# Kernel tuning notes

Measured on AMD Instinct MI355X. Metric: run time of the kernel, lower is better.

## Reference

```python
"""Hybrid streaming-encoder block (1 layer): Conformer-style macaron SwiGLU pair around a
Hymba-style parallel-head-group token mixer that combines RetNet multi-scale retention and
GLA gated linear attention, both in chunk-causal chunkwise-recurrent form (chunk = 64 frames).

Inputs:  x (BATCH, SEQ, D_MODEL) float32 plus per-layer parameters stacked on a leading DEPTH axis.
Output:  (BATCH, SEQ, D_MODEL).
"""
import jax, jax.numpy as jnp
from jax import lax
import numpy as np

D_MODEL = 1024
BATCH = 4
SEQ = 4096
DEPTH = 1

CHUNK = 64
RMS_EPS = 1e-6
ROPE_BASE = 10000.0
RET_HEADS = 4
RET_V = D_MODEL // 2
RET_QK = RET_V // 2
GLA_HEADS = 4
GLA_V = D_MODEL - RET_V
GLA_QK = GLA_V // 2
GLA_GATE_RANK = 16
GLA_GATE_NORM = 16.0
MIX_WIDTH = RET_V + GLA_V
IN_SIZES = (RET_QK, RET_QK, RET_V, RET_V, GLA_QK, GLA_QK, GLA_V, GLA_V, GLA_GATE_RANK)
IN_WIDTH = sum(IN_SIZES)
D_FF = ((8 * D_MODEL // 3 + 127) // 128) * 128


def rms_norm(x, g):
    xf = x.astype(jnp.float32)
    y = xf * lax.rsqrt(jnp.mean(xf * xf, axis=-1, keepdims=True) + RMS_EPS)
    return (y * g.astype(jnp.float32)).astype(x.dtype)


def swiglu(h, w_gate, w_up, w_down):
    return (jax.nn.silu(h @ w_gate) * (h @ w_up)) @ w_down


def split_heads(t, n_heads):
    b, t_len, w = t.shape
    return t.reshape(b, t_len, n_heads, w // n_heads).transpose(0, 2, 1, 3)


def merge_heads(t):
    b, h, t_len, d = t.shape
    return t.transpose(0, 2, 1, 3).reshape(b, t_len, h * d)


def rotary(t, pos):
    dk = t.shape[-1]
    half = dk // 2
    inv = ROPE_BASE ** (-jnp.arange(half, dtype=jnp.float32) * 2.0 / dk)
    ang = pos[:, None] * inv[None, :]
    cos, sin = jnp.cos(ang), jnp.sin(ang)
    t1, t2 = t[..., :half], t[..., half:]
    return jnp.concatenate([t1 * cos - t2 * sin, t1 * sin + t2 * cos], axis=-1)


def head_rms(o):
    return o * lax.rsqrt(jnp.mean(o * o, axis=-1, keepdims=True) + RMS_EPS)


def chunk_decay_attention(q, k, v, log_a):
    """Chunk-causal decayed linear attention.
    q, k: (B, H, T, dk); v: (B, H, T, dv); log_a: (b, H, T, dk or 1), log decay <= 0.
    Frame i reads key j of its own chunk with decay exp(-|Bc_i - Bc_j|) (product of the
    per-step decays between them) and all earlier chunks through the recurrent state
    S_t = diag(a_t) S_{t-1} + k_t^T v_t. Returns (B, H, T, dv) float32."""
    bsz, n_h, t_len, dk = q.shape
    n_chunks = t_len // CHUNK
    per_key = log_a.shape[-1] != 1
    qf, kf, vf = (z.astype(jnp.float32) for z in (q, k, v))
    la = log_a.astype(jnp.float32)

    def to_chunks(z):
        return z.reshape(z.shape[0], z.shape[1], n_chunks, CHUNK, z.shape[-1]).transpose(2, 0, 1, 3, 4)

    b_cum = jnp.cumsum(to_chunks(la), axis=3)
    xs = (to_chunks(qf), to_chunks(kf), to_chunks(vf), b_cum)

    def step(state, inp):
        q_c, k_c, v_c, b_c = inp
        decay = jnp.exp(-jnp.abs(b_c[..., :, None, :] - b_c[..., None, :, :]))
        if per_key:
            scores = jnp.einsum('bhik,bhjk,bhijk->bhij', q_c, k_c, decay)
        else:
            scores = jnp.einsum('bhik,bhjk->bhij', q_c, k_c) * decay[..., 0]
        out = (jnp.einsum('bhij,bhjv->bhiv', scores, v_c)
               + jnp.einsum('bhik,bhkv->bhiv', q_c * jnp.exp(b_c), state))
        b_last = b_c[..., -1:, :]
        state = (jnp.exp(b_last[..., 0, :])[..., None] * state
                 + jnp.einsum('bhjk,bhjv->bhkv', k_c * jnp.exp(b_last - b_c), v_c))
        return state, out

    s0 = jnp.zeros((bsz, n_h, dk, v.shape[-1]), jnp.float32)
    _, outs = lax.scan(step, s0, xs)
    return outs.transpose(1, 2, 0, 3, 4).reshape(bsz, n_h, t_len, v.shape[-1])


def hybrid_mixer(h, w_in, ret_norm_g, gla_w_a2, gla_b_a, gla_norm_g, w_out):
    t_len = h.shape[1]
    pos = jnp.arange(t_len, dtype=jnp.float32)
    proj = h @ w_in
    offsets = [int(o) for o in np.cumsum(IN_SIZES)[:-1]]
    (r_q, r_k, r_v, r_g, g_q, g_k, g_v, g_g, g_low) = jnp.split(proj, offsets, axis=-1)

    rdk = RET_QK // RET_HEADS
    rq = rotary(split_heads(r_q, RET_HEADS), pos)
    rk = rotary(split_heads(r_k, RET_HEADS), pos) * (rdk ** -0.5)
    rv = split_heads(r_v, RET_HEADS)
    log_gamma = jnp.log(1.0 - 2.0 ** (-5.0 - jnp.arange(RET_HEADS, dtype=jnp.float32)))
    ret_log_a = jnp.broadcast_to(log_gamma[None, :, None, None], (1, RET_HEADS, t_len, 1))
    o_ret = head_rms(chunk_decay_attention(rq, rk, rv, ret_log_a))
    o_ret = (merge_heads(o_ret) * ret_norm_g.astype(jnp.float32)).astype(h.dtype) * jax.nn.silu(r_g)

    gdk = GLA_QK // GLA_HEADS
    gq = split_heads(g_q, GLA_HEADS) * (gdk ** -0.5)
    gk = split_heads(g_k, GLA_HEADS)
    gv = split_heads(g_v, GLA_HEADS)
    gate_logit = (g_low @ gla_w_a2 + gla_b_a).astype(jnp.float32)
    gla_log_a = split_heads(jax.nn.log_sigmoid(gate_logit) / GLA_GATE_NORM, GLA_HEADS)
    o_gla = head_rms(chunk_decay_attention(gq, gk, gv, gla_log_a))
    o_gla = (merge_heads(o_gla) * gla_norm_g.astype(jnp.float32)).astype(h.dtype) * jax.nn.silu(g_g)

    return jnp.concatenate([o_ret, o_gla], axis=-1) @ w_out


def setup_inputs(seed: int = 0) -> dict:
    key = jax.random.key(seed)
    ks = jax.random.split(key, 20)
    f32 = jnp.float32

    def nrm(k, shape, fan_in):
        return jax.random.normal(k, shape, f32) * (fan_in ** -0.5)

    def gain(k, shape):
        return 1.0 + 0.02 * jax.random.normal(k, shape, f32)

    return {
        "x": jax.random.normal(ks[0], (BATCH, SEQ, D_MODEL), f32),
        "ffn1_norm_g": gain(ks[1], (DEPTH, D_MODEL)),
        "ffn1_w_gate": nrm(ks[2], (DEPTH, D_MODEL, D_FF), D_MODEL),
        "ffn1_w_up": nrm(ks[3], (DEPTH, D_MODEL, D_FF), D_MODEL),
        "ffn1_w_down": nrm(ks[4], (DEPTH, D_FF, D_MODEL), D_FF),
        "mix_norm_g": gain(ks[5], (DEPTH, D_MODEL)),
        "w_in": nrm(ks[6], (DEPTH, D_MODEL, IN_WIDTH), D_MODEL),
        "ret_norm_g": gain(ks[7], (DEPTH, RET_V)),
        "gla_w_a2": nrm(ks[8], (DEPTH, GLA_GATE_RANK, GLA_QK), GLA_GATE_RANK),
        "gla_b_a": 0.1 * jax.random.normal(ks[9], (DEPTH, GLA_QK), f32),
        "gla_norm_g": gain(ks[10], (DEPTH, GLA_V)),
        "w_out": nrm(ks[11], (DEPTH, MIX_WIDTH, D_MODEL), MIX_WIDTH),
        "ffn2_norm_g": gain(ks[12], (DEPTH, D_MODEL)),
        "ffn2_w_gate": nrm(ks[13], (DEPTH, D_MODEL, D_FF), D_MODEL),
        "ffn2_w_up": nrm(ks[14], (DEPTH, D_MODEL, D_FF), D_MODEL),
        "ffn2_w_down": nrm(ks[15], (DEPTH, D_FF, D_MODEL), D_FF),
        "final_norm_g": gain(ks[16], (D_MODEL,)),
    }


def reference(x, ffn1_norm_g, ffn1_w_gate, ffn1_w_up, ffn1_w_down, mix_norm_g, w_in,
              ret_norm_g, gla_w_a2, gla_b_a, gla_norm_g, w_out, ffn2_norm_g,
              ffn2_w_gate, ffn2_w_up, ffn2_w_down, final_norm_g):
    for l in range(DEPTH):
        x = x + 0.5 * swiglu(rms_norm(x, ffn1_norm_g[l]), ffn1_w_gate[l], ffn1_w_up[l], ffn1_w_down[l])
        x = x + hybrid_mixer(rms_norm(x, mix_norm_g[l]), w_in[l], ret_norm_g[l], gla_w_a2[l],
                             gla_b_a[l], gla_norm_g[l], w_out[l])
        x = x + 0.5 * swiglu(rms_norm(x, ffn2_norm_g[l]), ffn2_w_gate[l], ffn2_w_up[l], ffn2_w_down[l])
    return rms_norm(x, final_norm_g)
```

## Files before the change

kernel.hip:

```cpp
#include <hip/hip_runtime.h>
#include <cstdio>
#include <cstdint>
#include <hip/hip_cooperative_groups.h>
namespace pg8 {
#define PG8_LAS __attribute__((address_space(3)))
typedef unsigned short bf16_t;
typedef short bf16x8 __attribute__((ext_vector_type(8)));
typedef float f32x4 __attribute__((ext_vector_type(4)));
typedef unsigned u32x4 __attribute__((ext_vector_type(4)));
constexpr int BM = 256, BK = 64, HALF = 128, HTB = HALF * BK * 2  , STAGE_BYTES = 8 * HTB, NXCD = 8, WGM = 8;

__host__ __device__ __forceinline__ int lds_byte(int r, int c) { const int st = (r >> 4) * 2 + (c >> 5), rr = r & 15, cc = c & 31, ob = rr * 64 + cc * 2; return st * 1024 + (ob ^ (((ob >> 9) & 1) << 5)); }
__host__ __device__ __forceinline__ void stage_rc(int b, int& R, int& C) { const int st = b / 1024, sb = b % 1024, swz = sb ^ (((sb >> 9) & 1) << 5); R = (st >> 1) * 16 + swz / 64; C = (st & 1) * 32 + (swz % 64) / 2; }
__host__ __device__ __forceinline__ int perm32(int rho) { const int n = rho >> 4, i = rho & 15; return 8 * (i >> 2) + 4 * n + (i & 3); }

struct Unit { int pm, pn; };
struct Gemm { const bf16_t* A; const bf16_t* Bt; int M, N, K; };

struct StaticOrder {
    int nM, nN, nwg, G, c;
    __host__ __device__ void init(int M, int N, int G_, int c_) { nM = M / BM; nN = N / BM; nwg = nM * nN; G = G_; c = c_; }
    __host__ __device__ bool next(int i, Unit& u) const {
        const long L = (long)i * G + c; if (L >= nwg) return false;
        int wgid = (int)L; { const int q = nwg / NXCD, r = nwg % NXCD, xcd = wgid % NXCD, off = wgid / NXCD; wgid = (xcd < r ? xcd * (q + 1) : r * (q + 1) + (xcd - r) * q) + off; }
        const int nig = WGM * nN, gid = wgid / nig, fm = gid * WGM, gsz = (nM - fm) < WGM ? (nM - fm) : WGM;
        u.pm = fm + ((wgid % nig) % gsz); u.pn = (wgid % nig) / gsz; return true;
    }
    __device__ __forceinline__ void a_ready(const Unit&) const {}
    __device__ __forceinline__ void done(const Unit&) const {}
};

__device__ __forceinline__ unsigned cvt_pk_bf16(float lo, float hi) { unsigned r; asm volatile("v_cvt_pk_bf16_f32 %0, %1, %2" : "=v"(r) : "v"(lo), "v"(hi)); return r; }
typedef float f32x2 __attribute__((ext_vector_type(2)));
__device__ __forceinline__ f32x2 gelu_pk(f32x2 v) {
    const f32x2 av = __builtin_elementwise_abs(v), d = av * 0.2316418882f + 1.0f;
    f32x2 t; t.x = __builtin_amdgcn_rcpf(d.x); t.y = __builtin_amdgcn_rcpf(d.y);
    f32x2 q = t * 0.5307027145f + (-0.7265760135f); q = q * t + 0.7107068705f; q = q * t + (-0.142248368f); q = q * t + 0.127414796f; q = q * t;
    const f32x2 s = (v * v) * (-0.72134752044f);
    f32x2 e; e.x = __builtin_amdgcn_exp2f(s.x); e.y = __builtin_amdgcn_exp2f(s.y);
    const f32x2 m = v * (q * e), r = v - m;
    f32x2 o; o.x = v.x < 0.f ? m.x : r.x; o.y = v.y < 0.f ? m.y : r.y; return o;
}

template <int ACT  > struct EpiBf16 {
    static constexpr bool PERM = true, AFTER_DRAIN = false; static_assert(ACT == 0 || ACT == 1, "EpiBf16: ACT is 0 (none) or 1 (gelu_pk)");
    bf16_t* O; int ldc; const float* bias; int split_cols; size_t split_stride; float scale0;
    __device__ __forceinline__ void operator()(const f32x4 (&acc)[2][2][4][2], const Unit& u, int wr, int wc, int fr, int fq) const {
        const int row0 = u.pm * BM + wr * 64 + fr; int colt = u.pn * BM; bf16_t* base = O;
        float sc = 1.f; if (split_cols) { const int t = colt / split_cols; base += (size_t)t * split_stride; colt -= t * split_cols; if (t == 0) sc = scale0; }
        const int col0 = colt + wc * 32 + 8 * fq, bcol0 = u.pn * BM + wc * 32 + 8 * fq;
        f32x4 bv[2][2];
#pragma unroll
        for (int bj = 0; bj < 2; ++bj)
#pragma unroll
            for (int n = 0; n < 2; ++n) bv[bj][n] = bias ? *(const f32x4*)(bias + bcol0 + bj * HALF + 4 * n) : (f32x4){0.f, 0.f, 0.f, 0.f};
#pragma unroll
        for (int ai = 0; ai < 2; ++ai)
#pragma unroll
            for (int m = 0; m < 4; ++m) { bf16_t* rowp = base + (size_t)(row0 + ai * HALF + m * 16) * ldc + col0;
#pragma unroll
                for (int bj = 0; bj < 2; ++bj) { f32x4 v0 = acc[ai][bj][m][0] + bv[bj][0], v1 = acc[ai][bj][m][1] + bv[bj][1];
                    if (ACT == 1) { f32x2 a = gelu_pk((f32x2){v0[0], v0[1]}), b = gelu_pk((f32x2){v0[2], v0[3]}), c = gelu_pk((f32x2){v1[0], v1[1]}), d = gelu_pk((f32x2){v1[2], v1[3]});
                        v0 = (f32x4){a.x, a.y, b.x, b.y}; v1 = (f32x4){c.x, c.y, d.x, d.y}; }
                    v0 = v0 * sc; v1 = v1 * sc; u32x4 w; w.x = cvt_pk_bf16(v0[0], v0[1]); w.y = cvt_pk_bf16(v0[2], v0[3]); w.z = cvt_pk_bf16(v1[0], v1[1]); w.w = cvt_pk_bf16(v1[2], v1[3]);
                    *(u32x4*)(rowp + bj * HALF) = w; } }
    }
};
template <class Epi, class Sched, bool ALIGN_EPI = false, bool SP2 = false>
__device__ __forceinline__ void gemm_phase(PG8_LAS unsigned char* lds, const Gemm g, const Sched& S, const Epi& E) {
    const int tid = threadIdx.x, wid = __builtin_amdgcn_readfirstlane(tid >> 6), lane = tid & 63, wr = wid >> 2, wc = wid & 3, fr = lane & 15, fq = lane >> 4;
    const int K = g.K, nt = K / BK;
    unsigned voffA[2], voffB[2];
#pragma unroll
    for (int i = 0; i < 2; ++i) { int R, C; stage_rc(tid * 16 + i * 8192, R, C); const int Rb = Epi::PERM ? ((R & ~31) + perm32(R & 31)) : R;
        voffA[i] = (unsigned)(R * K + C) * 2u; voffB[i] = (unsigned)(Rb * K + C) * 2u; }
    const size_t kstep = (size_t)(BK * 2);
    const size_t hstep = (size_t)HALF * K * 2;
    const size_t tstep = 2 * hstep;
    const unsigned ldsw = (unsigned)wid * 1024u;
    const int aoff = lds_byte(wr * 64 + fr, fq * 8), boff = lds_byte(wc * 32 + fr, fq * 8);
#define PG8_SA(b, h) (((b) * 2 + (h)) * HTB)
#define PG8_SB(b, h) ((4 + (b) * 2 + (h)) * HTB)
#define PG8_STAGE(bufoff, gbase, voff) do { _Pragma("unroll") for (int _i = 0; _i < 2; ++_i) \
        __builtin_amdgcn_global_load_lds((const unsigned*)((const char*)(gbase) + (voff)[_i]), (PG8_LAS unsigned*)(lds + (bufoff) + ldsw + _i * 8192), 16, 0, 0); } while (0)
#define PG8_LDA(dst, b, h) do { _Pragma("unroll") for (int m = 0; m < 4; ++m) _Pragma("unroll") for (int k = 0; k < 2; ++k) dst[m][k] = *(const PG8_LAS bf16x8*)(lds + PG8_SA(b, h) + aoff + m * 2048 + k * 1024); } while (0)
#define PG8_LDB(dst, b, h) do { _Pragma("unroll") for (int n = 0; n < 2; ++n) _Pragma("unroll") for (int k = 0; k < 2; ++k) dst[n][k] = *(const PG8_LAS bf16x8*)(lds + PG8_SB(b, h) + boff + n * 2048 + k * 1024); } while (0)
#define PG8_MMA(ai, bj, At, Bt) do { __builtin_amdgcn_s_setprio(1); _Pragma("unroll") for (int m = 0; m < 4; ++m) _Pragma("unroll") for (int n = 0; n < 2; ++n) _Pragma("unroll") for (int k = 0; k < 2; ++k) \
        acc[ai][bj][m][n] = __builtin_amdgcn_mfma_f32_16x16x32_bf16(Bt[n][k], At[m][k], acc[ai][bj][m][n], 0, 0, 0); __builtin_amdgcn_s_setprio(0); } while (0)
#define PG8_WAIT_V(n) asm volatile("s_waitcnt vmcnt(" #n ")" ::: "memory")
#define PG8_WAIT_L(n) asm volatile("s_waitcnt lgkmcnt(" #n ")" ::: "memory")
#define PG8_BAR __builtin_amdgcn_s_barrier()
#define PG8_SCHED __builtin_amdgcn_sched_barrier(0)
    Unit cur, nxt; int ui = 0;
    if (!S.next(0, cur)) return;
    f32x4 acc[2][2][4][2];
#pragma unroll
    for (int a = 0; a < 2; ++a)
#pragma unroll
        for (int b = 0; b < 2; ++b)
#pragma unroll
            for (int m = 0; m < 4; ++m)
#pragma unroll
                for (int n = 0; n < 2; ++n) acc[a][b][m][n] = (f32x4){0.f, 0.f, 0.f, 0.f};
    bf16x8 At[4][2], B0[2][2], B1[2][2];
    const char* cA = (const char*)g.A + (size_t)cur.pm * tstep; const char* cB = (const char*)g.Bt + (size_t)cur.pn * tstep;
    S.a_ready(cur);
    if constexpr (SP2) {
        PG8_STAGE(PG8_SB(0, 0), cB, voffB); PG8_STAGE(PG8_SB(0, 1), cB + hstep, voffB); PG8_STAGE(PG8_SA(0, 0), cA, voffA); PG8_STAGE(PG8_SA(0, 1), cA + hstep, voffA);
        if (wr == 1) PG8_BAR;
        PG8_WAIT_V(2); PG8_BAR;
        PG8_STAGE(PG8_SB(1, 0), cB + kstep, voffB); PG8_STAGE(PG8_SA(1, 0), cA + kstep, voffA); PG8_STAGE(PG8_SB(1, 1), cB + hstep + kstep, voffB);
        PG8_WAIT_V(6); PG8_BAR;
    } else {
        PG8_STAGE(PG8_SB(0, 0), cB, voffB); PG8_STAGE(PG8_SA(0, 0), cA, voffA); PG8_STAGE(PG8_SB(0, 1), cB + hstep, voffB); PG8_STAGE(PG8_SA(0, 1), cA + hstep, voffA);
        if (wr == 1) PG8_BAR;
        PG8_WAIT_V(4); PG8_BAR;
        PG8_STAGE(PG8_SB(1, 0), cB + kstep, voffB); PG8_STAGE(PG8_SA(1, 0), cA + kstep, voffA); PG8_STAGE(PG8_SB(1, 1), cB + hstep + kstep, voffB);
        PG8_WAIT_V(6); PG8_BAR;
    }
    for (;;) {
        const bool has_next = S.next(ui + 1, nxt);
        const char* nA = has_next ? (const char*)g.A + (size_t)nxt.pm * tstep : cA; const char* nB = has_next ? (const char*)g.Bt + (size_t)nxt.pn * tstep : cB;
        for (int t = 0; t < nt; t += 2) {
            const bool last = (t == nt - 2);
            const char* a1 = cA + (size_t)(t + 1) * kstep;
            const char* a2 = last ? nA : cA + (size_t)(t + 2) * kstep; const char* b2 = last ? nB : cB + (size_t)(t + 2) * kstep;
            const char* a3 = a2 + kstep; const char* b3 = b2 + kstep;
            if (last && has_next) S.a_ready(nxt);
            if constexpr (SP2) {
            PG8_LDB(B0, 0, 0); PG8_LDB(B1, 0, 1); PG8_SCHED; PG8_LDA(At, 0, 0); PG8_STAGE(PG8_SA(1, 1), a1 + hstep, voffA);
            PG8_WAIT_V(8); PG8_WAIT_L(0); PG8_BAR; PG8_MMA(0, 0, At, B0); PG8_MMA(0, 1, At, B1); PG8_BAR; PG8_SCHED;
            PG8_LDA(At, 0, 1); PG8_STAGE(PG8_SB(0, 0), b2, voffB); PG8_STAGE(PG8_SB(0, 1), b2 + hstep, voffB); PG8_STAGE(PG8_SA(0, 0), a2, voffA);
            PG8_WAIT_V(8); PG8_WAIT_L(0); PG8_BAR; PG8_MMA(1, 0, At, B0); PG8_MMA(1, 1, At, B1); PG8_BAR; PG8_SCHED;
            PG8_LDB(B0, 1, 0); PG8_LDB(B1, 1, 1); PG8_SCHED; PG8_LDA(At, 1, 0); PG8_STAGE(PG8_SA(0, 1), a2 + hstep, voffA);
            PG8_WAIT_V(8); PG8_WAIT_L(0); PG8_BAR; PG8_MMA(0, 0, At, B0); PG8_MMA(0, 1, At, B1); PG8_BAR; PG8_SCHED;
            PG8_LDA(At, 1, 1); PG8_STAGE(PG8_SB(1, 0), b3, voffB); PG8_STAGE(PG8_SB(1, 1), b3 + hstep, voffB); PG8_STAGE(PG8_SA(1, 0), a3, voffA);
            PG8_WAIT_V(8); PG8_WAIT_L(0); PG8_BAR; PG8_MMA(1, 0, At, B0); PG8_MMA(1, 1, At, B1); PG8_BAR; PG8_SCHED;
            } else {
            PG8_LDB(B0, 0, 0); PG8_SCHED; PG8_LDA(At, 0, 0); PG8_STAGE(PG8_SA(1, 1), a1 + hstep, voffA);
            PG8_WAIT_L(8); PG8_BAR; PG8_WAIT_L(0); PG8_MMA(0, 0, At, B0); PG8_BAR; PG8_SCHED;
            PG8_LDB(B1, 0, 1); PG8_STAGE(PG8_SB(0, 0), b2, voffB);
            PG8_BAR; PG8_WAIT_L(0); PG8_MMA(0, 1, At, B1); PG8_BAR;
            PG8_LDA(At, 0, 1); PG8_STAGE(PG8_SA(0, 0), a2, voffA);
            PG8_BAR; PG8_WAIT_L(0); PG8_MMA(1, 0, At, B0); PG8_BAR; PG8_SCHED;
            PG8_STAGE(PG8_SB(0, 1), b2 + hstep, voffB);
            PG8_WAIT_V(6); PG8_BAR; PG8_MMA(1, 1, At, B1); PG8_BAR;
            PG8_LDB(B0, 1, 0); PG8_SCHED; PG8_LDA(At, 1, 0); PG8_STAGE(PG8_SA(0, 1), a2 + hstep, voffA);
            PG8_WAIT_L(8); PG8_BAR; PG8_WAIT_L(0); PG8_MMA(0, 0, At, B0); PG8_BAR; PG8_SCHED;
            PG8_LDB(B1, 1, 1); PG8_STAGE(PG8_SB(1, 0), b3, voffB);
            PG8_BAR; PG8_WAIT_L(0); PG8_MMA(0, 1, At, B1); PG8_BAR;
            PG8_LDA(At, 1, 1); PG8_STAGE(PG8_SA(1, 0), a3, voffA);
            PG8_BAR; PG8_WAIT_L(0); PG8_MMA(1, 0, At, B0); PG8_BAR; PG8_SCHED;
            PG8_STAGE(PG8_SB(1, 1), b3 + hstep, voffB);
            PG8_WAIT_V(6); PG8_BAR; PG8_MMA(1, 1, At, B1); PG8_BAR;
            }
        }
        if constexpr (ALIGN_EPI) { if (wr == 0) PG8_BAR; }
        if constexpr (!Epi::AFTER_DRAIN) { E(acc, cur, wr, wc, fr, fq); S.done(cur); }
        if (!has_next) break;
#pragma unroll
        for (int a = 0; a < 2; ++a)
#pragma unroll
            for (int b = 0; b < 2; ++b)
#pragma unroll
                for (int m = 0; m < 4; ++m)
#pragma unroll
                    for (int n = 0; n < 2; ++n) acc[a][b][m][n] = (f32x4){0.f, 0.f, 0.f, 0.f};
        cur = nxt; cA = nA; cB = nB; ++ui;
        if constexpr (ALIGN_EPI) { if (wr == 1) PG8_BAR; }
    }
    PG8_WAIT_V(0);
    if constexpr (!ALIGN_EPI) { if (wr == 0) PG8_BAR; }
    PG8_BAR;
    if constexpr (Epi::AFTER_DRAIN) { E.fused(acc, cur, wr, wc, fr, fq, lds, wid, lane); S.done(cur); }
#undef PG8_SA
#undef PG8_SB
#undef PG8_STAGE
#undef PG8_LDA
#undef PG8_LDB
#undef PG8_MMA
#undef PG8_WAIT_V
#undef PG8_WAIT_L
#undef PG8_BAR
#undef PG8_SCHED
}
}

#ifndef PG8_SP2
#define PG8_SP2 true
#endif
#ifndef PG8_ALIGN
#define PG8_ALIGN true
#endif
namespace cg = cooperative_groups;
#define GAS __attribute__((address_space(1)))
#define LAS __attribute__((address_space(3)))
typedef unsigned short bf16;
typedef unsigned v4u __attribute__((ext_vector_type(4)));
typedef unsigned v2u __attribute__((ext_vector_type(2)));
typedef float f32x4 __attribute__((ext_vector_type(4)));
typedef float f32x2v __attribute__((ext_vector_type(2)));
typedef short bf16x8 __attribute__((ext_vector_type(8)));

constexpr int NWAVES = 8, NTHR = 512;
constexpr int BATCH = 4, T = 4096, D = 1024, M = BATCH * T, FF = 2816, NGU = 2 * FF, INW = 3088, LDP = 3328, CH = 64, NCH = T / CH;
constexpr int NUNITS = BATCH * 8 * NCH;
constexpr float RMS_EPS = 1e-6f;
constexpr size_t MiB = 1u << 20;
constexpr size_t WS_WGU1 = 0, WS_WD1 = 11 * MiB, WS_WIN = 33 * MiB / 2, WS_WOUT = 23 * MiB, WS_WGU2 = 25 * MiB, WS_WD2 = 36 * MiB;
constexpr size_t WS_TAB = 42 * MiB, WS_DEC = 43 * MiB, WS_H = 46 * MiB, WS_ST = WS_H, WS_PROJ = 78 * MiB, WS_ACT = WS_PROJ, WS_KV = 182 * MiB, WS_O = WS_KV, WS_END = 246 * MiB;
static_assert(WS_WD1 + (size_t)D * FF * 2 <= WS_WIN && WS_WIN + (size_t)LDP * D * 2 <= WS_WOUT && WS_WD2 + (size_t)D * FF * 2 <= WS_TAB, "ws map");
static_assert(WS_PROJ + (size_t)M * LDP * 2 <= WS_KV && WS_KV + (size_t)NUNITS * 8192 * 4 <= WS_END, "ws map");
constexpr size_t WS_CTL = 44 * MiB, CTL_BYTES = 16384;
constexpr int LDS_BYTES = 147456, MISC_OFF = 131072 + 64;
constexpr int PB = 144;
constexpr int L_QP = 0, L_QM = 9216, L_KP = 18432, L_KM = 27648, L_QE = 36864, L_VT = 46080, L_PS = 64512, L_BS = 73728, L_LOW = 90368, L_TOT = 94464, L_RED = 96512, L_KDT = 0;

__device__ __forceinline__ unsigned pk2(float lo, float hi) { return pg8::cvt_pk_bf16(lo, hi); }
__device__ __forceinline__ float bf2f(unsigned h) { return __builtin_bit_cast(float, h << 16); }
__device__ __forceinline__ float bflo(unsigned w) { return __builtin_bit_cast(float, w << 16); }
__device__ __forceinline__ float bfhi(unsigned w) { return __builtin_bit_cast(float, w & 0xffff0000u); }
__device__ __forceinline__ float wave_sum(float v) {
#pragma unroll
    for (int o = 1; o < 64; o <<= 1) v += __shfl_xor(v, o);
    return v;
}
__device__ __forceinline__ float silu_f(float g) { return g * __builtin_amdgcn_rcpf(1.0f + __expf(-g)); }

#define XB_TMO      128
#define XB_XCNT(j)  (256  + 64 * (j))
#define XB_XSUB(j)  (1280 + 64 * (j))
#define XB_XGEN(j)  (2304 + 64 * (j))
#define XB_TOP      3328
#define XB_TOPGEN   3392
#define XCD_BAR_WORDS 3456
#define XB_SPIN_CAP (1u << 18)

__device__ __forceinline__ unsigned xb_ld(unsigned* p)              { return __hip_atomic_load(p, __ATOMIC_RELAXED, __HIP_MEMORY_SCOPE_AGENT); }
__device__ __forceinline__ unsigned xb_add(unsigned* p, unsigned v) { return __hip_atomic_fetch_add(p, v, __ATOMIC_RELAXED, __HIP_MEMORY_SCOPE_AGENT); }
__device__ __forceinline__ unsigned xb_xcc_id() { return (unsigned)__builtin_amdgcn_s_getreg((3 << 11) | 20) & 0xFu; }
#define XB_SPIN(cond, bar) do { unsigned _sp = 0; while (cond) { __builtin_amdgcn_s_sleep(1); \
    if ((++_sp & 255u) == 0u) { if (xb_ld(&(bar)[XB_TMO])) break; if (_sp > XB_SPIN_CAP) { atomicAdd(&(bar)[XB_TMO], 1u); break; } } } } while (0)

struct XcdBarrier {
    unsigned* bar; unsigned x;
    volatile LAS unsigned* st;
};

__device__ __forceinline__ XcdBarrier xcd_barrier_post(unsigned* bar, volatile LAS unsigned* st) {
    XcdBarrier b; b.bar = bar; b.x = xb_xcc_id(); b.st = st;
    if (threadIdx.x == 0) (void)xb_add(&bar[XB_XCNT(b.x)], 1u);
    return b;
}
__device__ __forceinline__ void xcd_barrier_complete(unsigned* bar, unsigned x, unsigned& nloc, unsigned& nx) {
    const unsigned G = gridDim.x * gridDim.y * gridDim.z;
    unsigned sum, cnt, mine, sp = 0u;
    for (;;) {
        sum = 0u; cnt = 0u; mine = 0u;
#pragma unroll
        for (unsigned j = 0; j < 16; ++j) { const unsigned c = xb_ld(&bar[XB_XCNT(j)]); sum += c; cnt += (c > 0u) ? 1u : 0u; mine = (j == x) ? c : mine; }
        if (sum == G) break;
        __builtin_amdgcn_s_sleep(1);
        if ((++sp & 255u) == 0u) { if (xb_ld(&bar[XB_TMO])) break; if (sp > XB_SPIN_CAP) { atomicAdd(&bar[XB_TMO], 1u); break; } }
    }
    nloc = mine > 0u ? mine : 1u; nx = cnt > 0u ? cnt : 1u;
}

__device__ __forceinline__ void xcd_barrier(const XcdBarrier& b) {
    asm volatile("s_waitcnt vmcnt(0)" ::: "memory");
    __syncthreads();
    if (threadIdx.x == 0) {
        unsigned* bar = b.bar;
        __builtin_amdgcn_s_waitcnt(0);
        unsigned nloc = b.st[0], nx = b.st[1];
        if (nloc == 0u) { xcd_barrier_complete(bar, b.x, nloc, nx); b.st[0] = nloc; b.st[1] = nx; }
        const unsigned old = xb_add(&bar[XB_XSUB(b.x)], 1u);
        const unsigned gen = old / nloc;
        if (old + 1u == (gen + 1u) * nloc) {
            __builtin_amdgcn_fence(__ATOMIC_RELEASE, "agent");
            asm volatile("s_waitcnt vmcnt(0)" ::: "memory");
            const unsigned og = xb_add(&bar[XB_TOP], 1u);
            const unsigned tg = og / nx;
            if (og + 1u == (tg + 1u) * nx) xb_add(&bar[XB_TOPGEN], 1u);
            else XB_SPIN(xb_ld(&bar[XB_TOPGEN]) == tg, bar);
            __builtin_amdgcn_fence(__ATOMIC_ACQUIRE, "agent");
            xb_add(&bar[XB_XGEN(b.x)], 1u);
            asm volatile("s_waitcnt vmcnt(0)" ::: "memory");
        } else {
            XB_SPIN(xb_ld(&bar[XB_XGEN(b.x)]) == gen, bar);
            __builtin_amdgcn_fence(__ATOMIC_ACQUIRE, "agent");
            asm volatile("s_waitcnt vmcnt(0)" ::: "memory");
        }
    }
    __syncthreads();
}

struct EpiSwiGLU {
    static constexpr bool PERM = true, AFTER_DRAIN = false;
    bf16* O; int ldc;
    __device__ __forceinline__ void operator()(const pg8::f32x4 (&acc)[2][2][4][2], const pg8::Unit& u, int wr, int wc, int fr, int fq) const {
        const int row0 = u.pm * 256 + wr * 64 + fr, col0 = u.pn * 128 + wc * 32 + 8 * fq;
#pragma unroll
        for (int ai = 0; ai < 2; ++ai)
#pragma unroll
            for (int m = 0; m < 4; ++m) {
                bf16* rowp = O + (size_t)(row0 + ai * 128 + m * 16) * ldc + col0;
                const pg8::f32x4 g0 = acc[ai][0][m][0], g1 = acc[ai][0][m][1], u0 = acc[ai][1][m][0], u1 = acc[ai][1][m][1];
                v4u w;
                w.x = pk2(silu_f(g0[0]) * u0[0], silu_f(g0[1]) * u0[1]); w.y = pk2(silu_f(g0[2]) * u0[2], silu_f(g0[3]) * u0[3]);
                w.z = pk2(silu_f(g1[0]) * u1[0], silu_f(g1[1]) * u1[1]); w.w = pk2(silu_f(g1[2]) * u1[2], silu_f(g1[3]) * u1[3]);
                *(v4u*)rowp = w;
            }
    }
};
struct EpiResid {
    static constexpr bool PERM = false, AFTER_DRAIN = false;
    const float* base; float* out; int ldc; float scale;
    __device__ __forceinline__ void operator()(const pg8::f32x4 (&acc)[2][2][4][2], const pg8::Unit& u, int wr, int wc, int fr, int fq) const {
        const int col0 = u.pn * 256 + wc * 32 + 4 * fq;
#pragma unroll
        for (int ai = 0; ai < 2; ++ai)
#pragma unroll
            for (int m = 0; m < 4; ++m) {
                const size_t off = (size_t)(u.pm * 256 + ai * 128 + wr * 64 + m * 16 + fr) * ldc + col0;
#pragma unroll
                for (int bj = 0; bj < 2; ++bj)
#pragma unroll
                    for (int n = 0; n < 2; ++n) {
                        const pg8::f32x4 bs = *(const pg8::f32x4*)(base + off + bj * 128 + n * 16);
                        *(pg8::f32x4*)(out + off + bj * 128 + n * 16) = bs + acc[ai][bj][m][n] * scale;
                    }
                asm volatile("" ::: "memory");
            }
    }
};

__device__ __forceinline__ void transpose_item(const float* W, int K, int N, bf16* WT, int nblk, int mode, LAS float* scr, int item, int lane) {
    const int kb = item / nblk, nb = item % nblk, k0 = 64 * kb, n0 = 32 * nb;
    const int nn = n0 + (lane & 31); const bool ok = nn < N;
#pragma unroll 8
    for (int i = 0; i < 32; ++i) { const int kk = 2 * i + (lane >> 5); scr[kk * 33 + (lane & 31)] = ok ? W[(size_t)(k0 + kk) * N + nn] : 0.f; }
    asm volatile("s_waitcnt lgkmcnt(0)" ::: "memory");
    const int c = lane & 7;
    const int drow0 = mode == 0 ? n0 : (256 * (n0 >> 7) + (n0 & 127) + (mode == 2 ? 128 : 0));
#pragma unroll
    for (int j = 0; j < 4; ++j) { const int n = (lane >> 3) + 8 * j; const LAS float* s = scr + (8 * c) * 33 + n;
        v4u o; o.x = pk2(s[0 * 33], s[1 * 33]); o.y = pk2(s[2 * 33], s[3 * 33]); o.z = pk2(s[4 * 33], s[5 * 33]); o.w = pk2(s[6 * 33], s[7 * 33]);
        *(v4u*)(WT + (size_t)(drow0 + n) * K + k0 + 8 * c) = o; }
    asm volatile("s_waitcnt lgkmcnt(0)" ::: "memory");
}
__device__ __forceinline__ void norm_row_bf16(const float* xrow, const float* g, bf16* orow, int lane) {
    const f32x4* xr = (const f32x4*)xrow + lane; const f32x4* gr = (const f32x4*)g + lane;
    f32x4 v[4]; float s = 0.f;
#pragma unroll
    for (int j = 0; j < 4; ++j) { v[j] = xr[64 * j]; s += (v[j].x * v[j].x + v[j].y * v[j].y) + (v[j].z * v[j].z + v[j].w * v[j].w); }
    const float r = 1.0f / sqrtf(wave_sum(s) * (1.f / D) + RMS_EPS);
    v2u* o8 = (v2u*)orow + lane;
#pragma unroll
    for (int j = 0; j < 4; ++j) { const f32x4 gg = gr[64 * j]; v2u o; o.x = pk2(v[j].x * r * gg.x, v[j].y * r * gg.y); o.y = pk2(v[j].z * r * gg.z, v[j].w * r * gg.w); o8[64 * j] = o; }
}
__device__ __forceinline__ void norm_row_f32(float* xrow, const float* g, int lane) {
    f32x4* xr = (f32x4*)xrow + lane; const f32x4* gr = (const f32x4*)g + lane;
    f32x4 v[4]; float s = 0.f;
#pragma unroll
    for (int j = 0; j < 4; ++j) { v[j] = xr[64 * j]; s += (v[j].x * v[j].x + v[j].y * v[j].y) + (v[j].z * v[j].z + v[j].w * v[j].w); }
    const float r = 1.0f / sqrtf(wave_sum(s) * (1.f / D) + RMS_EPS);
#pragma unroll
    for (int j = 0; j < 4; ++j) { const f32x4 gg = gr[64 * j]; xr[64 * j] = (f32x4){v[j].x * r * gg.x, v[j].y * r * gg.y, v[j].z * r * gg.z, v[j].w * r * gg.w}; }
}

struct UnitInfo { int b, h8, n, h; bool gla; size_t m0; int qcol, kcol, vcol, gcol, ocol; };
__device__ __forceinline__ UnitInfo unit_info(int u) {
    UnitInfo I; I.n = u & 63; I.h8 = (u >> 6) & 7; I.b = u >> 9; I.gla = I.h8 >= 4; I.h = I.h8 & 3; I.m0 = (size_t)I.b * T + (size_t)I.n * CH;
    const int base = I.gla ? 1536 : 0;
    I.qcol = base + 64 * I.h; I.kcol = base + 256 + 64 * I.h; I.vcol = base + 512 + 128 * I.h; I.gcol = base + 1024 + 128 * I.h; I.ocol = (I.gla ? 512 : 0) + 128 * I.h;
    return I;
}
__device__ __forceinline__ void attn_compute_b(LAS unsigned char* lds, const UnitInfo& I, const bf16* proj, const float* w_a2, const float* b_a, int tid) {
    LAS float* BS = (LAS float*)(lds + L_BS); LAS float* LOW = (LAS float*)(lds + L_LOW); LAS float* TOT = (LAS float*)(lds + L_TOT);
    const int k = tid & 63, w = tid >> 6;
    if (I.gla) {
        { const int j = tid >> 3, r = (tid & 7) * 2; const unsigned v = *(const unsigned*)(proj + (I.m0 + j) * LDP + 3072 + r); LOW[j * 16 + r] = bflo(v); LOW[j * 16 + r + 1] = bfhi(v); }
        float wa[16];
#pragma unroll
        for (int r = 0; r < 16; ++r) wa[r] = w_a2[r * 256 + 64 * I.h + k];
        const float ba = b_a[64 * I.h + k];
        __syncthreads();
        float la[8]; float run = 0.f;
#pragma unroll
        for (int jj = 0; jj < 8; ++jj) {
            const LAS f32x4* lp = (const LAS f32x4*)(LOW + (8 * w + jj) * 16);
            float z = ba;
#pragma unroll
            for (int q = 0; q < 4; ++q) { const f32x4 l4 = lp[q]; z += l4.x * wa[4 * q] + l4.y * wa[4 * q + 1] + l4.z * wa[4 * q + 2] + l4.w * wa[4 * q + 3]; }
            const float ls = fminf(z, 0.f) - __logf(1.0f + __expf(-fabsf(z)));
            run += ls * 0.0625f; la[jj] = run;
        }
        TOT[w * 64 + k] = run;
        __syncthreads();
        float off = 0.f;
#pragma unroll
        for (int w2 = 0; w2 < 7; ++w2) off += (w2 < w) ? TOT[w2 * 64 + k] : 0.f;
#pragma unroll
        for (int jj = 0; jj < 8; ++jj) BS[(8 * w + jj) * 65 + k] = la[jj] + off;
    } else {
        const float lg = __logf(1.0f - exp2f(-5.0f - (float)I.h));
#pragma unroll
        for (int jj = 0; jj < 8; ++jj) BS[(8 * w + jj) * 65 + k] = (float)(8 * w + jj + 1) * lg;
    }
    __syncthreads();
}
__device__ __forceinline__ void load_qk8(const bf16* p, float (&lo)[4], float (&hi)[4]) {
    const v2u x = *(const v2u*)p, y = *(const v2u*)(p + 32);
    lo[0] = bflo(x.x); lo[1] = bfhi(x.x); lo[2] = bflo(x.y); lo[3] = bfhi(x.y);
    hi[0] = bflo(y.x); hi[1] = bfhi(y.x); hi[2] = bflo(y.y); hi[3] = bfhi(y.y);
}
__device__ __forceinline__ void rotary8(const float* tabp, float (&lo)[4], float (&hi)[4]) {
    const f32x4 t0 = ((const f32x4*)tabp)[0], t1 = ((const f32x4*)tabp)[1];
    const float c[4] = {t0.x, t0.z, t1.x, t1.z}, s[4] = {t0.y, t0.w, t1.y, t1.w};
#pragma unroll
    for (int e = 0; e < 4; ++e) { const float a = lo[e], b = hi[e]; lo[e] = a * c[e] - b * s[e]; hi[e] = a * s[e] + b * c[e]; }
}
__device__ __forceinline__ int swz_off(int row, int col) { return row * PB + ((((col >> 3) ^ (row >> 3)) & 7) << 4) + (col & 7) * 2; }
__device__ __forceinline__ void stage_vt(LAS unsigned char* lds, const UnitInfo& I, const bf16* proj, int tid) {
    const int c = tid & 15;
#pragma unroll
    for (int p = 0; p < 2; ++p) {
        const int j = (tid >> 4) + 32 * p;
        const v4u x = *(const v4u*)(proj + (I.m0 + j) * LDP + I.vcol + 8 * c);
        const unsigned xs[4] = {x.x, x.y, x.z, x.w};
#pragma unroll
        for (int e = 0; e < 8; ++e) { const unsigned short val = (unsigned short)((xs[e >> 1] >> (16 * (e & 1))) & 0xffffu);
            *(LAS unsigned short*)(lds + L_VT + swz_off(8 * c + e, j)) = val; }
    }
}
__device__ __forceinline__ bf16x8 frag_plain(LAS unsigned char* base, int t16, int kk, int lane) { const int row = 16 * t16 + (lane & 15); return *(const LAS bf16x8*)(base + row * PB + (32 * kk + 8 * (lane >> 4)) * 2); }
__device__ __forceinline__ bf16x8 frag_swz(LAS unsigned char* base, int t16, int kk, int lane) { const int row = 16 * t16 + (lane & 15); const int jc = 4 * kk + (lane >> 4); return *(const LAS bf16x8*)(base + row * PB + (((jc ^ (row >> 3)) & 7) << 4)); }
#define MFMA16(X, Y, C) __builtin_amdgcn_mfma_f32_16x16x32_bf16((X), (Y), (C), 0, 0, 0)

__device__ __forceinline__ void attn_pass_a(LAS unsigned char* lds, int u, const bf16* proj, const float* tab, const float* w_a2, const float* b_a, float* KV, float* DEC, int tid) {
    const UnitInfo I = unit_info(u); const int lane = tid & 63, w = tid >> 6;
    LAS float* BS = (LAS float*)(lds + L_BS);
    attn_compute_b(lds, I, proj, w_a2, b_a, tid);
    {
        const int j = tid >> 3, g = tid & 7;
        float klo[4], khi[4];
        load_qk8(proj + (I.m0 + j) * LDP + I.kcol + 4 * g, klo, khi);
        if (!I.gla) { rotary8(tab + ((size_t)(I.n * CH + j) * 32 + 4 * g) * 2, klo, khi);
#pragma unroll
            for (int e = 0; e < 4; ++e) { klo[e] *= 0.125f; khi[e] *= 0.125f; } }
#pragma unroll
        for (int e = 0; e < 4; ++e) {
            const int c0 = 4 * g + e, c1 = c0 + 32;
            const float d0 = __expf(BS[63 * 65 + c0] - BS[j * 65 + c0]), d1 = __expf(BS[63 * 65 + c1] - BS[j * 65 + c1]);
            *(LAS unsigned short*)(lds + L_KDT + swz_off(c0, j)) = (unsigned short)(pk2(klo[e] * d0, 0.f) & 0xffffu);
            *(LAS unsigned short*)(lds + L_KDT + swz_off(c1, j)) = (unsigned short)(pk2(khi[e] * d1, 0.f) & 0xffffu);
        }
        if (tid < 64) DEC[(size_t)u * 64 + tid] = __expf(BS[63 * 65 + tid]);
    }
    stage_vt(lds, I, proj, tid);
    __syncthreads();
    {
        const int vt = w; float* KVu = KV + (size_t)u * 8192;
#pragma unroll
        for (int kt = 0; kt < 4; ++kt) {
            f32x4 acc = {0.f, 0.f, 0.f, 0.f};
#pragma unroll
            for (int kk = 0; kk < 2; ++kk) acc = MFMA16(frag_swz(lds + L_VT, vt, kk, lane), frag_swz(lds + L_KDT, kt, kk, lane), acc);
            const int v0 = 16 * vt + 4 * (lane >> 4), k = 16 * kt + (lane & 15);
#pragma unroll
            for (int e = 0; e < 4; ++e) KVu[(v0 + e) * 64 + k] = acc[e];
        }
    }
}
__device__ __forceinline__ void attn_pass_c(LAS unsigned char* lds, int u, const bf16* proj, const float* tab, const float* w_a2, const float* b_a, const bf16* ST, const float* ng_ret, const float* ng_gla, bf16* O, int tid) {
    const UnitInfo I = unit_info(u); const int lane = tid & 63, w = tid >> 6;
    LAS float* BS = (LAS float*)(lds + L_BS); LAS float* RED = (LAS float*)(lds + L_RED);
    attn_compute_b(lds, I, proj, w_a2, b_a, tid);
    {
        const int j = tid >> 3, g = tid & 7;
        float qlo[4], qhi[4], klo[4], khi[4];
        load_qk8(proj + (I.m0 + j) * LDP + I.qcol + 4 * g, qlo, qhi);
        load_qk8(proj + (I.m0 + j) * LDP + I.kcol + 4 * g, klo, khi);
        if (!I.gla) { const float* tp = tab + ((size_t)(I.n * CH + j) * 32 + 4 * g) * 2; rotary8(tp, qlo, qhi); rotary8(tp, klo, khi);
#pragma unroll
            for (int e = 0; e < 4; ++e) { klo[e] *= 0.125f; khi[e] *= 0.125f; } }
        else {
#pragma unroll
            for (int e = 0; e < 4; ++e) { qlo[e] *= 0.125f; qhi[e] *= 0.125f; } }
        float qp[8], qm[8], kp[8], km[8], qe[8];
#pragma unroll
        for (int e = 0; e < 4; ++e) {
            const int c0 = 4 * g + e, c1 = c0 + 32;
            const float b0 = BS[j * 65 + c0], b1 = BS[j * 65 + c1], r0 = BS[32 * 65 + c0], r1 = BS[32 * 65 + c1];
            const float p0 = __expf(b0 - r0), m0 = __expf(r0 - b0), p1 = __expf(b1 - r1), m1 = __expf(r1 - b1), e0 = __expf(b0), e1 = __expf(b1);
            qp[e] = qlo[e] * p0; qm[e] = qlo[e] * m0; kp[e] = klo[e] * p0; km[e] = klo[e] * m0; qe[e] = qlo[e] * e0;
            qp[4 + e] = qhi[e] * p1; qm[4 + e] = qhi[e] * m1; kp[4 + e] = khi[e] * p1; km[4 + e] = khi[e] * m1; qe[4 + e] = qhi[e] * e1;
        }
        const int o0 = j * PB + 8 * g, o1 = o0 + 64;
#define ST8(OFF, A) do { *(LAS v2u*)(lds + (OFF) + o0) = (v2u){pk2(A[0], A[1]), pk2(A[2], A[3])}; *(LAS v2u*)(lds + (OFF) + o1) = (v2u){pk2(A[4], A[5]), pk2(A[6], A[7])}; } while (0)
        ST8(L_QP, qp); ST8(L_QM, qm); ST8(L_KP, kp); ST8(L_KM, km); ST8(L_QE, qe);
#undef ST8
    }
    stage_vt(lds, I, proj, tid);
    __syncthreads();
    {
        const int jt = w & 3;
#pragma unroll
        for (int ii = 0; ii < 2; ++ii) {
            const int it = (w >> 2) * 2 + ii;
            f32x4 lo = {0.f, 0.f, 0.f, 0.f}, hi = {0.f, 0.f, 0.f, 0.f};
#pragma unroll
            for (int kk = 0; kk < 2; ++kk) { lo = MFMA16(frag_plain(lds + L_KM, jt, kk, lane), frag_plain(lds + L_QP, it, kk, lane), lo);
                                             hi = MFMA16(frag_plain(lds + L_KP, jt, kk, lane), frag_plain(lds + L_QM, it, kk, lane), hi); }
            const int i = 16 * it + (lane & 15), j0 = 16 * jt + 4 * (lane >> 4);
            float s[4];
#pragma unroll
            for (int e = 0; e < 4; ++e) s[e] = (j0 + e <= i) ? lo[e] : hi[e];
            *(LAS v2u*)(lds + L_PS + i * PB + j0 * 2) = (v2u){pk2(s[0], s[1]), pk2(s[2], s[3])};
        }
    }
    __syncthreads();
    {
        const int it = w & 3, vh = w >> 2; const bf16* STu = ST + (size_t)u * 8192;
        f32x4 acc[4];
#pragma unroll
        for (int a = 0; a < 4; ++a) acc[a] = (f32x4){0.f, 0.f, 0.f, 0.f};
#pragma unroll
        for (int kk = 0; kk < 2; ++kk) {
            const bf16x8 y1 = frag_plain(lds + L_PS, it, kk, lane), y2 = frag_plain(lds + L_QE, it, kk, lane);
#pragma unroll
            for (int a = 0; a < 4; ++a) { const int vt = 4 * vh + a;
                const bf16x8 x2 = *(const bf16x8*)(STu + (16 * vt + (lane & 15)) * 64 + 32 * kk + 8 * (lane >> 4));
                acc[a] = MFMA16(frag_swz(lds + L_VT, vt, kk, lane), y1, acc[a]);
                acc[a] = MFMA16(x2, y2, acc[a]); }
        }
        float ss = 0.f;
#pragma unroll
        for (int a = 0; a < 4; ++a) ss += (acc[a].x * acc[a].x + acc[a].y * acc[a].y) + (acc[a].z * acc[a].z + acc[a].w * acc[a].w);
        ss += __shfl_xor(ss, 16); ss += __shfl_xor(ss, 32);
        const int i = 16 * it + (lane & 15);
        if ((lane >> 4) == 0) RED[i * 2 + vh] = ss;
        __syncthreads();
        const float r = 1.0f / sqrtf((RED[i * 2] + RED[i * 2 + 1]) * (1.f / 128.f) + RMS_EPS);
        const float* ng = (I.gla ? ng_gla : ng_ret) + 128 * I.h;
        const bf16* grow = proj + (I.m0 + i) * LDP + I.gcol; bf16* orow = O + (I.m0 + i) * D + I.ocol;
#pragma unroll
        for (int a = 0; a < 4; ++a) { const int v0 = 16 * (4 * vh + a) + 4 * (lane >> 4);
            const v2u gv = *(const v2u*)(grow + v0); const f32x4 g4 = *(const f32x4*)(ng + v0);
            const float o0 = acc[a].x * r * g4.x * silu_f(bflo(gv.x)), o1 = acc[a].y * r * g4.y * silu_f(bfhi(gv.x)), o2 = acc[a].z * r * g4.z * silu_f(bflo(gv.y)), o3 = acc[a].w * r * g4.w * silu_f(bfhi(gv.y));
            *(v2u*)(orow + v0) = (v2u){pk2(o0, o1), pk2(o2, o3)}; }
    }
}

struct Args { const float* in[17]; float* out; unsigned char* ws; int ph_lo, ph_hi; };
constexpr int N_PHASES = 13;
__global__ void __launch_bounds__(NTHR, 2) fwd_kernel(Args a) {
    extern __shared__ __attribute__((aligned(16))) unsigned char lds_raw[];
    LAS unsigned char* lds = (LAS unsigned char*)lds_raw;
    cg::grid_group grid = cg::this_grid();
    const int tid = threadIdx.x, lane = tid & 63, wave = __builtin_amdgcn_readfirstlane(tid >> 6);
    const int G = gridDim.x, bx = blockIdx.x;
    const int gw = bx * NWAVES + wave, NGW = G * NWAVES;
    const long gt = (long)bx * NTHR + tid, NGT = (long)G * NTHR;
    unsigned char* ws = a.ws;
    const float* x = a.in[0];
    const float *ffn1_g = a.in[1], *ffn1_wg = a.in[2], *ffn1_wu = a.in[3], *ffn1_wd = a.in[4], *mix_g = a.in[5], *w_in = a.in[6], *ret_ng = a.in[7], *w_a2 = a.in[8], *b_a = a.in[9],
                *gla_ng = a.in[10], *w_out = a.in[11], *ffn2_g = a.in[12], *ffn2_wg = a.in[13], *ffn2_wu = a.in[14], *ffn2_wd = a.in[15], *fin_g = a.in[16];
    float* out = a.out;
    bf16 *Wgu1 = (bf16*)(ws + WS_WGU1), *Wd1 = (bf16*)(ws + WS_WD1), *Win = (bf16*)(ws + WS_WIN), *Wout = (bf16*)(ws + WS_WOUT), *Wgu2 = (bf16*)(ws + WS_WGU2), *Wd2 = (bf16*)(ws + WS_WD2);
    float* TAB = (float*)(ws + WS_TAB); float* DEC = (float*)(ws + WS_DEC); bf16* H = (bf16*)(ws + WS_H); bf16* STb = (bf16*)(ws + WS_ST);
    bf16* PROJ = (bf16*)(ws + WS_PROJ); bf16* ACT = (bf16*)(ws + WS_ACT); float* KV = (float*)(ws + WS_KV); bf16* Ob = (bf16*)(ws + WS_O);
    const int lo = a.ph_lo, hi = a.ph_hi;
    if (tid < 16) ((LAS unsigned*)(lds + 131072))[tid + 0] = 0u;
    if (tid < 32) ((LAS unsigned*)(lds + 131072))[tid + 16] = 0u;
    __syncthreads();
    XcdBarrier bar = xcd_barrier_post((unsigned*)(ws + WS_CTL), (volatile LAS unsigned*)(lds + MISC_OFF));
    if (hi > 1000) grid.sync();
#define IN(k) (lo <= (k) && (k) < hi)
#define SEAM(k) do { if (IN(k) && IN((k) + 1)) xcd_barrier(bar); } while (0)

    if (IN(0)) {
        LAS float* scr = (LAS float*)(lds + wave * 16384);
        constexpr int I_G = (D / 64) * (FF / 32), I_D = (FF / 64) * (D / 32), I_IN = (D / 64) * 97, I_O = (D / 64) * (D / 32);
        constexpr int NITEMS = 6 * I_G + I_IN + I_O;
        static_assert(I_G == I_D, "items");
        for (int it = gw; it < NITEMS; it += NGW) {
            int r = it;
            if (r < I_G) { transpose_item(ffn1_wg, D, FF, Wgu1, FF / 32, 1, scr, r, lane); continue; } r -= I_G;
            if (r < I_G) { transpose_item(ffn1_wu, D, FF, Wgu1, FF / 32, 2, scr, r, lane); continue; } r -= I_G;
            if (r < I_D) { transpose_item(ffn1_wd, FF, D, Wd1, D / 32, 0, scr, r, lane); continue; } r -= I_D;
            if (r < I_G) { transpose_item(ffn2_wg, D, FF, Wgu2, FF / 32, 1, scr, r, lane); continue; } r -= I_G;
            if (r < I_G) { transpose_item(ffn2_wu, D, FF, Wgu2, FF / 32, 2, scr, r, lane); continue; } r -= I_G;
            if (r < I_D) { transpose_item(ffn2_wd, FF, D, Wd2, D / 32, 0, scr, r, lane); continue; } r -= I_D;
            if (r < I_IN) { transpose_item(w_in, D, INW, Win, 97, 0, scr, r, lane); continue; } r -= I_IN;
            transpose_item(w_out, D, D, Wout, D / 32, 0, scr, r, lane);
        }
        { v4u* z = (v4u*)(Win + (size_t)3104 * D); const long nz = (long)(LDP - 3104) * D * 2 / 16; for (long i = gt; i < nz; i += NGT) z[i] = (v4u){0u, 0u, 0u, 0u}; }
        for (long i = gt; i < (long)T * 32; i += NGT) { const int pos = (int)(i >> 5), f = (int)(i & 31);
            const float inv = powf(10000.0f, -(float)f * (1.0f / 32.0f)); const float ang = (float)pos * inv;
            *(f32x2v*)(TAB + 2 * i) = (f32x2v){cosf(ang), sinf(ang)}; }
        for (int m = gw; m < M; m += NGW) norm_row_bf16(x + (size_t)m * D, ffn1_g, H + (size_t)m * D, lane);
    }
    SEAM(0);
    if (IN(1)) { pg8::Gemm g{H, Wgu1, M, NGU, D}; pg8::StaticOrder S; S.init(M, NGU, G, bx); EpiSwiGLU E{ACT, FF};
        pg8::gemm_phase<EpiSwiGLU, pg8::StaticOrder, PG8_ALIGN, PG8_SP2>(lds, g, S, E); }
    SEAM(1);
    if (IN(2)) { pg8::Gemm g{ACT, Wd1, M, D, FF}; pg8::StaticOrder S; S.init(M, D, G, bx); EpiResid E{x, out, D, 0.5f};
        pg8::gemm_phase<EpiResid, pg8::StaticOrder, PG8_ALIGN, PG8_SP2>(lds, g, S, E); }
    SEAM(2);
    if (IN(3)) { for (int m = gw; m < M; m += NGW) norm_row_bf16(out + (size_t)m * D, mix_g, H + (size_t)m * D, lane); }
    SEAM(3);
    if (IN(4)) { pg8::Gemm g{H, Win, M, LDP, D}; pg8::StaticOrder S; S.init(M, LDP, G, bx); pg8::EpiBf16<0> E{PROJ, LDP, nullptr, 0, 0, 1.f};
        pg8::gemm_phase<pg8::EpiBf16<0>, pg8::StaticOrder, PG8_ALIGN, PG8_SP2>(lds, g, S, E); }
    SEAM(4);
    if (IN(5)) { for (int u = bx; u < NUNITS; u += G) attn_pass_a(lds, u, PROJ, TAB, w_a2, b_a, KV, DEC, tid); }
    SEAM(5);
    if (IN(6)) {
        for (long e2 = gt; e2 < (long)BATCH * 8 * 4096; e2 += NGT) {
            const int bh = (int)(e2 >> 12), el = (int)(e2 & 4095) * 2, k = el & 63;
            float r0 = 0.f, r1 = 0.f;
            for (int n0 = 0; n0 < NCH; n0 += 8) {
                f32x2v kv[8], dc[8];
#pragma unroll
                for (int q = 0; q < 8; ++q) { const size_t uu = (size_t)bh * 64 + n0 + q; kv[q] = *(const f32x2v*)(KV + uu * 8192 + el); dc[q] = *(const f32x2v*)(DEC + uu * 64 + k); }
#pragma unroll
                for (int q = 0; q < 8; ++q) { const size_t uu = (size_t)bh * 64 + n0 + q; *(unsigned*)(STb + uu * 8192 + el) = pk2(r0, r1); r0 = dc[q].x * r0 + kv[q].x; r1 = dc[q].y * r1 + kv[q].y; }
            }
        }
    }
    SEAM(6);
    if (IN(7)) { for (int u = bx; u < NUNITS; u += G) attn_pass_c(lds, u, PROJ, TAB, w_a2, b_a, STb, ret_ng, gla_ng, Ob, tid); }
    SEAM(7);
    if (IN(8)) { pg8::Gemm g{Ob, Wout, M, D, D}; pg8::StaticOrder S; S.init(M, D, G, bx); EpiResid E{out, out, D, 1.0f};
        pg8::gemm_phase<EpiResid, pg8::StaticOrder, PG8_ALIGN, PG8_SP2>(lds, g, S, E); }
    SEAM(8);
    if (IN(9)) { for (int m = gw; m < M; m += NGW) norm_row_bf16(out + (size_t)m * D, ffn2_g, H + (size_t)m * D, lane); }
    SEAM(9);
    if (IN(10)) { pg8::Gemm g{H, Wgu2, M, NGU, D}; pg8::StaticOrder S; S.init(M, NGU, G, bx); EpiSwiGLU E{ACT, FF};
        pg8::gemm_phase<EpiSwiGLU, pg8::StaticOrder, PG8_ALIGN, PG8_SP2>(lds, g, S, E); }
    SEAM(10);
    if (IN(11)) { pg8::Gemm g{ACT, Wd2, M, D, FF}; pg8::StaticOrder S; S.init(M, D, G, bx); EpiResid E{out, out, D, 0.5f};
        pg8::gemm_phase<EpiResid, pg8::StaticOrder, PG8_ALIGN, PG8_SP2>(lds, g, S, E); }
    SEAM(11);
    if (IN(12)) { for (int m = gw; m < M; m += NGW) norm_row_f32(out + (size_t)m * D, fin_g, lane); }
#undef IN
#undef SEAM
}

#ifndef MK_N_LAUNCHES
#define MK_N_LAUNCHES 1
#endif
extern "C" void kernel_launch(void* const* d_in, const int* in_sizes, int n_in, void* d_out, int out_size, void* d_ws, size_t ws_size, hipStream_t stream) {
    static int grid = 0;
    if (grid == 0) {
        if (n_in != 17 || in_sizes[0] != M * D || out_size != M * D || ws_size < WS_END) { fprintf(stderr, "kernel_launch: unexpected shapes (n_in %d, in0 %d, out %d, ws %zu)\n", n_in, n_in > 0 ? in_sizes[0] : -1, out_size, ws_size); grid = -1; return; }
        int dev = 0, cus = 0, per_cu = 0;
        if (hipGetDevice(&dev) != hipSuccess || hipDeviceGetAttribute(&cus, hipDeviceAttributeMultiprocessorCount, dev) != hipSuccess) { grid = -1; return; }
        if (hipFuncSetAttribute((const void*)fwd_kernel, hipFuncAttributeMaxDynamicSharedMemorySize, LDS_BYTES) != hipSuccess) { fprintf(stderr, "kernel_launch: hipFuncSetAttribute failed\n"); grid = -1; return; }
        if (hipOccupancyMaxActiveBlocksPerMultiprocessor(&per_cu, (const void*)fwd_kernel, NTHR, LDS_BYTES) != hipSuccess || per_cu < 1) { fprintf(stderr, "kernel_launch: occupancy query says %d\n", per_cu); per_cu = 1; }
        (void)hipGetLastError();
        grid = cus * per_cu;
    }
    if (grid < 0) return;
    if (hipMemsetAsync((char*)d_ws + WS_CTL, 0, CTL_BYTES, stream) != hipSuccess) { fprintf(stderr, "kernel_launch: memset failed\n"); return; }
    Args a{};
    for (int i = 0; i < 17; ++i) a.in[i] = (const float*)d_in[i];
    a.out = (float*)d_out; a.ws = (unsigned char*)d_ws;
#if MK_N_LAUNCHES == 1
    a.ph_lo = 0; a.ph_hi = N_PHASES;
    void* args[] = {&a};
    hipError_t e = hipLaunchCooperativeKernel((const void*)fwd_kernel, dim3(grid), dim3(NTHR), args, LDS_BYTES, stream);
    if (e != hipSuccess) fprintf(stderr, "cooperative launch failed: %s (grid %d)\n", hipGetErrorString(e), grid);
#else
    for (int p = 0; p < N_PHASES; ++p) { a.ph_lo = p; a.ph_hi = p + 1; hipLaunchKernelGGL(fwd_kernel, dim3(grid), dim3(NTHR), LDS_BYTES, stream, a); }
#endif
}
```

Measured before the change: 977.4 us.

## Fuse RMSNorm into residual GEMM epilogues and prefetch attention unit inputs

Removes the two standalone RMSNorm phases before the mixer projection and FFN2. The residual GEMM epilogues now write a bf16 copy of the new residual plus per-row partial sums of squares. The norm gains are folded into the transposed weights, and the following GEMM scales each output row by the reciprocal RMS read from LDS. The attention passes a and c are also restructured to prefetch the next unit's raw inputs into registers while the current unit computes, and they use lighter LDS-only barriers. This saves two full passes over the activations and two grid-wide syncs. In exchange, the norm is applied after the bf16 matmul rather than before it, which changes rounding, and register pressure rises.

```diff
diff --git a/kernel.hip b/kernel.hip
--- a/kernel.hip
+++ b/kernel.hip
@@ -14,7 +14,7 @@
 __host__ __device__ __forceinline__ void stage_rc(int b, int& R, int& C) { const int st = b / 1024, sb = b % 1024, swz = sb ^ (((sb >> 9) & 1) << 5); R = (st >> 1) * 16 + swz / 64; C = (st & 1) * 32 + (swz % 64) / 2; }
 __host__ __device__ __forceinline__ int perm32(int rho) { const int n = rho >> 4, i = rho & 15; return 8 * (i >> 2) + 4 * n + (i & 3); }
 
-struct Unit { int pm, pn; };
+struct Unit { int pm, pn, ord; };
 struct Gemm { const bf16_t* A; const bf16_t* Bt; int M, N, K; };
 
 struct StaticOrder {
@@ -24,7 +24,7 @@
         const long L = (long)i * G + c; if (L >= nwg) return false;
         int wgid = (int)L; { const int q = nwg / NXCD, r = nwg % NXCD, xcd = wgid % NXCD, off = wgid / NXCD; wgid = (xcd < r ? xcd * (q + 1) : r * (q + 1) + (xcd - r) * q) + off; }
         const int nig = WGM * nN, gid = wgid / nig, fm = gid * WGM, gsz = (nM - fm) < WGM ? (nM - fm) : WGM;
-        u.pm = fm + ((wgid % nig) % gsz); u.pn = (wgid % nig) / gsz; return true;
+        u.pm = fm + ((wgid % nig) % gsz); u.pn = (wgid % nig) / gsz; u.ord = i; return true;
     }
     __device__ __forceinline__ void a_ready(const Unit&) const {}
     __device__ __forceinline__ void done(const Unit&) const {}
@@ -67,7 +67,7 @@
     }
 };
 template <class Epi, class Sched, bool ALIGN_EPI = false, bool SP2 = false>
-__device__ __forceinline__ void gemm_phase(PG8_LAS unsigned char* lds, const Gemm g, const Sched& S, const Epi& E) {
+__device__ __forceinline__ void gemm_phase(PG8_LAS unsigned char* lds, const Gemm g, const Sched S, const Epi E) {
     const int tid = threadIdx.x, wid = __builtin_amdgcn_readfirstlane(tid >> 6), lane = tid & 63, wr = wid >> 2, wc = wid & 3, fr = lane & 15, fq = lane >> 4;
     const int K = g.K, nt = K / BK;
     unsigned voffA[2], voffB[2];
@@ -211,7 +211,7 @@
 constexpr size_t WS_TAB = 42 * MiB, WS_DEC = 43 * MiB, WS_H = 46 * MiB, WS_ST = WS_H, WS_PROJ = 78 * MiB, WS_ACT = WS_PROJ, WS_KV = 182 * MiB, WS_O = WS_KV, WS_END = 246 * MiB;
 static_assert(WS_WD1 + (size_t)D * FF * 2 <= WS_WIN && WS_WIN + (size_t)LDP * D * 2 <= WS_WOUT && WS_WD2 + (size_t)D * FF * 2 <= WS_TAB, "ws map");
 static_assert(WS_PROJ + (size_t)M * LDP * 2 <= WS_KV && WS_KV + (size_t)NUNITS * 8192 * 4 <= WS_END, "ws map");
-constexpr size_t WS_CTL = 44 * MiB, CTL_BYTES = 16384;
+constexpr size_t WS_CTL = 87 * MiB / 2, CTL_BYTES = 16384, WS_PART1 = 44 * MiB, WS_PART2 = 45 * MiB;
 constexpr int LDS_BYTES = 147456, MISC_OFF = 131072 + 64;
 constexpr int PB = 144;
 constexpr int L_QP = 0, L_QM = 9216, L_KP = 18432, L_KM = 27648, L_QE = 36864, L_VT = 46080, L_PS = 64512, L_BS = 73728, L_LOW = 90368, L_TOT = 94464, L_RED = 96512, L_KDT = 0;
@@ -295,17 +295,30 @@
     __syncthreads();
 }
 
-struct EpiSwiGLU {
+__device__ __forceinline__ float row_rstd(const float* part, int row) {
+    const pg8::f32x4* p = (const pg8::f32x4*)(part + (size_t)row * 16); const pg8::f32x4 a = p[0], b = p[1], c = p[2], d = p[3];
+    const float s = ((a[0] + a[1]) + (a[2] + a[3])) + ((b[0] + b[1]) + (b[2] + b[3])) + ((c[0] + c[1]) + (c[2] + c[3])) + ((d[0] + d[1]) + (d[2] + d[3]));
+    return 1.0f / sqrtf(s * (1.f / D) + RMS_EPS);
+}
+constexpr int RS_OFF = 131072 + 256, RS_UNITS = 14;
+template <class Sched> __device__ __forceinline__ void fill_rstd(LAS unsigned char* lds, const Sched& S, const float* part, int tid) {
+    LAS float* rs = (LAS float*)(lds + RS_OFF); pg8::Unit u;
+    for (int i = 0; i < RS_UNITS && S.next(i, u); ++i) if (tid < 256) rs[i * 256 + tid] = row_rstd(part, u.pm * 256 + tid);
+    __syncthreads();
+}
+template <bool SCALED> struct EpiSwiGLU {
     static constexpr bool PERM = true, AFTER_DRAIN = false;
-    bf16* O; int ldc;
+    bf16* O; int ldc; const LAS float* rs;
     __device__ __forceinline__ void operator()(const pg8::f32x4 (&acc)[2][2][4][2], const pg8::Unit& u, int wr, int wc, int fr, int fq) const {
         const int row0 = u.pm * 256 + wr * 64 + fr, col0 = u.pn * 128 + wc * 32 + 8 * fq;
 #pragma unroll
         for (int ai = 0; ai < 2; ++ai)
 #pragma unroll
             for (int m = 0; m < 4; ++m) {
-                bf16* rowp = O + (size_t)(row0 + ai * 128 + m * 16) * ldc + col0;
-                const pg8::f32x4 g0 = acc[ai][0][m][0], g1 = acc[ai][0][m][1], u0 = acc[ai][1][m][0], u1 = acc[ai][1][m][1];
+                const int row = row0 + ai * 128 + m * 16;
+                const float r = SCALED ? rs[(u.ord < RS_UNITS ? u.ord : 0) * 256 + (row & 255)] : 1.0f;
+                bf16* rowp = O + (size_t)row * ldc + col0;
+                const pg8::f32x4 g0 = acc[ai][0][m][0] * r, g1 = acc[ai][0][m][1] * r, u0 = acc[ai][1][m][0] * r, u1 = acc[ai][1][m][1] * r;
                 v4u w;
                 w.x = pk2(silu_f(g0[0]) * u0[0], silu_f(g0[1]) * u0[1]); w.y = pk2(silu_f(g0[2]) * u0[2], silu_f(g0[3]) * u0[3]);
                 w.z = pk2(silu_f(g1[0]) * u1[0], silu_f(g1[1]) * u1[1]); w.w = pk2(silu_f(g1[2]) * u1[2], silu_f(g1[3]) * u1[3]);
@@ -313,33 +326,60 @@
             }
     }
 };
-struct EpiResid {
+struct EpiProj {
+    static constexpr bool PERM = true, AFTER_DRAIN = false;
+    bf16* O; int ldc; const LAS float* rs;
+    __device__ __forceinline__ void operator()(const pg8::f32x4 (&acc)[2][2][4][2], const pg8::Unit& u, int wr, int wc, int fr, int fq) const {
+        const int row0 = u.pm * 256 + wr * 64 + fr, col0 = u.pn * 256 + wc * 32 + 8 * fq;
+#pragma unroll
+        for (int ai = 0; ai < 2; ++ai)
+#pragma unroll
+            for (int m = 0; m < 4; ++m) {
+                const int row = row0 + ai * 128 + m * 16;
+                const float r = rs[(u.ord < RS_UNITS ? u.ord : 0) * 256 + (row & 255)];
+                bf16* rowp = O + (size_t)row * ldc + col0;
+#pragma unroll
+                for (int bj = 0; bj < 2; ++bj) { const pg8::f32x4 v0 = acc[ai][bj][m][0] * r, v1 = acc[ai][bj][m][1] * r;
+                    v4u w; w.x = pk2(v0[0], v0[1]); w.y = pk2(v0[2], v0[3]); w.z = pk2(v1[0], v1[1]); w.w = pk2(v1[2], v1[3]);
+                    *(v4u*)(rowp + bj * 128) = w; }
+            }
+    }
+};
+template <bool STATS, size_t XB_OFF, size_t PART_OFF> struct EpiResid {
     static constexpr bool PERM = false, AFTER_DRAIN = false;
-    const float* base; float* out; int ldc; float scale;
+    const float* base; float* out; unsigned char* wsb; float scale;
     __device__ __forceinline__ void operator()(const pg8::f32x4 (&acc)[2][2][4][2], const pg8::Unit& u, int wr, int wc, int fr, int fq) const {
+        constexpr int ldc = D;
         const int col0 = u.pn * 256 + wc * 32 + 4 * fq;
+        unsigned char* w = wsb; asm volatile("" : "+s"(w));
+        bf16* const xb = (bf16*)(w + XB_OFF); float* const part = (float*)(w + PART_OFF);
 #pragma unroll
         for (int ai = 0; ai < 2; ++ai)
 #pragma unroll
             for (int m = 0; m < 4; ++m) {
-                const size_t off = (size_t)(u.pm * 256 + ai * 128 + wr * 64 + m * 16 + fr) * ldc + col0;
+                const int row = u.pm * 256 + ai * 128 + wr * 64 + m * 16 + fr;
+                const size_t off = (size_t)row * ldc + col0;
+                float ss = 0.f;
 #pragma unroll
                 for (int bj = 0; bj < 2; ++bj)
 #pragma unroll
                     for (int n = 0; n < 2; ++n) {
                         const pg8::f32x4 bs = *(const pg8::f32x4*)(base + off + bj * 128 + n * 16);
-                        *(pg8::f32x4*)(out + off + bj * 128 + n * 16) = bs + acc[ai][bj][m][n] * scale;
+                        const pg8::f32x4 o = bs + acc[ai][bj][m][n] * scale;
+                        *(pg8::f32x4*)(out + off + bj * 128 + n * 16) = o;
+                        if (STATS) { *(v2u*)(xb + off + bj * 128 + n * 16) = (v2u){pk2(o[0], o[1]), pk2(o[2], o[3])}; ss += (o[0] * o[0] + o[1] * o[1]) + (o[2] * o[2] + o[3] * o[3]); }
                     }
+                if (STATS) { ss += __shfl_xor(ss, 16); ss += __shfl_xor(ss, 32); if (fq == 0) part[(size_t)row * 16 + u.pn * 4 + wc] = ss; }
                 asm volatile("" ::: "memory");
             }
     }
 };
 
-__device__ __forceinline__ void transpose_item(const float* W, int K, int N, bf16* WT, int nblk, int mode, LAS float* scr, int item, int lane) {
+__device__ __forceinline__ void transpose_item(const float* W, int K, int N, bf16* WT, int nblk, int mode, LAS float* scr, int item, int lane, const float* gk = nullptr) {
     const int kb = item / nblk, nb = item % nblk, k0 = 64 * kb, n0 = 32 * nb;
     const int nn = n0 + (lane & 31); const bool ok = nn < N;
 #pragma unroll 8
-    for (int i = 0; i < 32; ++i) { const int kk = 2 * i + (lane >> 5); scr[kk * 33 + (lane & 31)] = ok ? W[(size_t)(k0 + kk) * N + nn] : 0.f; }
+    for (int i = 0; i < 32; ++i) { const int kk = 2 * i + (lane >> 5); scr[kk * 33 + (lane & 31)] = ok ? W[(size_t)(k0 + kk) * N + nn] * (gk ? gk[k0 + kk] : 1.0f) : 0.f; }
     asm volatile("s_waitcnt lgkmcnt(0)" ::: "memory");
     const int c = lane & 7;
     const int drow0 = mode == 0 ? n0 : (256 * (n0 >> 7) + (n0 & 127) + (mode == 2 ? 128 : 0));
@@ -369,6 +409,7 @@
     for (int j = 0; j < 4; ++j) { const f32x4 gg = gr[64 * j]; xr[64 * j] = (f32x4){v[j].x * r * gg.x, v[j].y * r * gg.y, v[j].z * r * gg.z, v[j].w * r * gg.w}; }
 }
 
+#define LBAR() do { asm volatile("s_waitcnt lgkmcnt(0)" ::: "memory"); __builtin_amdgcn_s_barrier(); asm volatile("" ::: "memory"); } while (0)
 struct UnitInfo { int b, h8, n, h; bool gla; size_t m0; int qcol, kcol, vcol, gcol, ocol; };
 __device__ __forceinline__ UnitInfo unit_info(int u) {
     UnitInfo I; I.n = u & 63; I.h8 = (u >> 6) & 7; I.b = u >> 9; I.gla = I.h8 >= 4; I.h = I.h8 & 3; I.m0 = (size_t)I.b * T + (size_t)I.n * CH;
@@ -376,28 +417,41 @@
     I.qcol = base + 64 * I.h; I.kcol = base + 256 + 64 * I.h; I.vcol = base + 512 + 128 * I.h; I.gcol = base + 1024 + 128 * I.h; I.ocol = (I.gla ? 512 : 0) + 128 * I.h;
     return I;
 }
-__device__ __forceinline__ void attn_compute_b(LAS unsigned char* lds, const UnitInfo& I, const bf16* proj, const float* w_a2, const float* b_a, int tid) {
+struct RawIn { unsigned low; v2u q0, q1, k0, k1; f32x4 t0, t1; v4u v0, v1; f32x4 wa0, wa1, wa2, wa3; float ba; };
+template <bool NEED_Q>
+__device__ __forceinline__ void attn_load(RawIn& R, int u, const bf16* proj, const float* tab, const float* w_a2, const float* b_a, int tid) {
+    const UnitInfo I = unit_info(u);
+    { const int j = tid >> 3, g = tid & 7; const bf16* rp = proj + (I.m0 + j) * LDP;
+      R.low = *(const unsigned*)(rp + 3072 + 2 * g);
+      R.k0 = *(const v2u*)(rp + I.kcol + 4 * g); R.k1 = *(const v2u*)(rp + I.kcol + 32 + 4 * g);
+      if (NEED_Q) { R.q0 = *(const v2u*)(rp + I.qcol + 4 * g); R.q1 = *(const v2u*)(rp + I.qcol + 32 + 4 * g); }
+      const float* tp = tab + ((size_t)(I.n * CH + j) * 32 + 4 * g) * 2; R.t0 = ((const f32x4*)tp)[0]; R.t1 = ((const f32x4*)tp)[1]; }
+    { const int c = tid & 15, j = tid >> 4; R.v0 = *(const v4u*)(proj + (I.m0 + j) * LDP + I.vcol + 8 * c); R.v1 = *(const v4u*)(proj + (I.m0 + j + 32) * LDP + I.vcol + 8 * c); }
+    { const int k = tid & 63; const float* wp = w_a2 + 64 * I.h + k;
+      R.wa0 = (f32x4){wp[0], wp[256], wp[512], wp[768]}; R.wa1 = (f32x4){wp[1024], wp[1280], wp[1536], wp[1792]};
+      R.wa2 = (f32x4){wp[2048], wp[2304], wp[2560], wp[2816]}; R.wa3 = (f32x4){wp[3072], wp[3328], wp[3584], wp[3840]}; R.ba = b_a[64 * I.h + k]; }
+}
+__device__ __forceinline__ void attn_compute_b(LAS unsigned char* lds, const UnitInfo& I, const RawIn& R, int tid) {
     LAS float* BS = (LAS float*)(lds + L_BS); LAS float* LOW = (LAS float*)(lds + L_LOW); LAS float* TOT = (LAS float*)(lds + L_TOT);
     const int k = tid & 63, w = tid >> 6;
     if (I.gla) {
-        { const int j = tid >> 3, r = (tid & 7) * 2; const unsigned v = *(const unsigned*)(proj + (I.m0 + j) * LDP + 3072 + r); LOW[j * 16 + r] = bflo(v); LOW[j * 16 + r + 1] = bfhi(v); }
-        float wa[16];
-#pragma unroll
-        for (int r = 0; r < 16; ++r) wa[r] = w_a2[r * 256 + 64 * I.h + k];
-        const float ba = b_a[64 * I.h + k];
-        __syncthreads();
+        { const int j = tid >> 3, r = (tid & 7) * 2; LOW[j * 16 + r] = bflo(R.low); LOW[j * 16 + r + 1] = bfhi(R.low); }
+        LBAR();
         float la[8]; float run = 0.f;
 #pragma unroll
         for (int jj = 0; jj < 8; ++jj) {
             const LAS f32x4* lp = (const LAS f32x4*)(LOW + (8 * w + jj) * 16);
-            float z = ba;
-#pragma unroll
-            for (int q = 0; q < 4; ++q) { const f32x4 l4 = lp[q]; z += l4.x * wa[4 * q] + l4.y * wa[4 * q + 1] + l4.z * wa[4 * q + 2] + l4.w * wa[4 * q + 3]; }
+            const f32x4 l0 = lp[0], l1 = lp[1], l2 = lp[2], l3 = lp[3];
+            float z = R.ba;
+            z += l0.x * R.wa0.x + l0.y * R.wa0.y + l0.z * R.wa0.z + l0.w * R.wa0.w;
+            z += l1.x * R.wa1.x + l1.y * R.wa1.y + l1.z * R.wa1.z + l1.w * R.wa1.w;
+            z += l2.x * R.wa2.x + l2.y * R.wa2.y + l2.z * R.wa2.z + l2.w * R.wa2.w;
+            z += l3.x * R.wa3.x + l3.y * R.wa3.y + l3.z * R.wa3.z + l3.w * R.wa3.w;
             const float ls = fminf(z, 0.f) - __logf(1.0f + __expf(-fabsf(z)));
             run += ls * 0.0625f; la[jj] = run;
         }
         TOT[w * 64 + k] = run;
-        __syncthreads();
+        LBAR();
         float off = 0.f;
 #pragma unroll
         for (int w2 = 0; w2 < 7; ++w2) off += (w2 < w) ? TOT[w2 * 64 + k] : 0.f;
@@ -408,26 +462,24 @@
 #pragma unroll
         for (int jj = 0; jj < 8; ++jj) BS[(8 * w + jj) * 65 + k] = (float)(8 * w + jj + 1) * lg;
     }
-    __syncthreads();
-}
-__device__ __forceinline__ void load_qk8(const bf16* p, float (&lo)[4], float (&hi)[4]) {
-    const v2u x = *(const v2u*)p, y = *(const v2u*)(p + 32);
+    LBAR();
+}
+__device__ __forceinline__ void unpack8(const v2u x, const v2u y, float (&lo)[4], float (&hi)[4]) {
     lo[0] = bflo(x.x); lo[1] = bfhi(x.x); lo[2] = bflo(x.y); lo[3] = bfhi(x.y);
     hi[0] = bflo(y.x); hi[1] = bfhi(y.x); hi[2] = bflo(y.y); hi[3] = bfhi(y.y);
 }
-__device__ __forceinline__ void rotary8(const float* tabp, float (&lo)[4], float (&hi)[4]) {
-    const f32x4 t0 = ((const f32x4*)tabp)[0], t1 = ((const f32x4*)tabp)[1];
+__device__ __forceinline__ void rotary8(const f32x4 t0, const f32x4 t1, float (&lo)[4], float (&hi)[4]) {
     const float c[4] = {t0.x, t0.z, t1.x, t1.z}, s[4] = {t0.y, t0.w, t1.y, t1.w};
 #pragma unroll
     for (int e = 0; e < 4; ++e) { const float a = lo[e], b = hi[e]; lo[e] = a * c[e] - b * s[e]; hi[e] = a * s[e] + b * c[e]; }
 }
 __device__ __forceinline__ int swz_off(int row, int col) { return row * PB + ((((col >> 3) ^ (row >> 3)) & 7) << 4) + (col & 7) * 2; }
-__device__ __forceinline__ void stage_vt(LAS unsigned char* lds, const UnitInfo& I, const bf16* proj, int tid) {
+__device__ __forceinline__ void stage_vt(LAS unsigned char* lds, const RawIn& R, int tid) {
     const int c = tid & 15;
 #pragma unroll
     for (int p = 0; p < 2; ++p) {
         const int j = (tid >> 4) + 32 * p;
-        const v4u x = *(const v4u*)(proj + (I.m0 + j) * LDP + I.vcol + 8 * c);
+        const v4u x = p ? R.v1 : R.v0;
         const unsigned xs[4] = {x.x, x.y, x.z, x.w};
 #pragma unroll
         for (int e = 0; e < 8; ++e) { const unsigned short val = (unsigned short)((xs[e >> 1] >> (16 * (e & 1))) & 0xffffu);
@@ -438,15 +490,15 @@
 __device__ __forceinline__ bf16x8 frag_swz(LAS unsigned char* base, int t16, int kk, int lane) { const int row = 16 * t16 + (lane & 15); const int jc = 4 * kk + (lane >> 4); return *(const LAS bf16x8*)(base + row * PB + (((jc ^ (row >> 3)) & 7) << 4)); }
 #define MFMA16(X, Y, C) __builtin_amdgcn_mfma_f32_16x16x32_bf16((X), (Y), (C), 0, 0, 0)
 
-__device__ __forceinline__ void attn_pass_a(LAS unsigned char* lds, int u, const bf16* proj, const float* tab, const float* w_a2, const float* b_a, float* KV, float* DEC, int tid) {
+__device__ __forceinline__ void attn_pass_a(LAS unsigned char* lds, int u, const RawIn& R, float* KV, float* DEC, int tid) {
     const UnitInfo I = unit_info(u); const int lane = tid & 63, w = tid >> 6;
     LAS float* BS = (LAS float*)(lds + L_BS);
-    attn_compute_b(lds, I, proj, w_a2, b_a, tid);
+    attn_compute_b(lds, I, R, tid);
     {
         const int j = tid >> 3, g = tid & 7;
         float klo[4], khi[4];
-        load_qk8(proj + (I.m0 + j) * LDP + I.kcol + 4 * g, klo, khi);
-        if (!I.gla) { rotary8(tab + ((size_t)(I.n * CH + j) * 32 + 4 * g) * 2, klo, khi);
+        unpack8(R.k0, R.k1, klo, khi);
+        if (!I.gla) { rotary8(R.t0, R.t1, klo, khi);
 #pragma unroll
             for (int e = 0; e < 4; ++e) { klo[e] *= 0.125f; khi[e] *= 0.125f; } }
 #pragma unroll
@@ -458,8 +510,8 @@
         }
         if (tid < 64) DEC[(size_t)u * 64 + tid] = __expf(BS[63 * 65 + tid]);
     }
-    stage_vt(lds, I, proj, tid);
-    __syncthreads();
+    stage_vt(lds, R, tid);
+    LBAR();
     {
         const int vt = w; float* KVu = KV + (size_t)u * 8192;
 #pragma unroll
@@ -473,16 +525,25 @@
         }
     }
 }
-__device__ __forceinline__ void attn_pass_c(LAS unsigned char* lds, int u, const bf16* proj, const float* tab, const float* w_a2, const float* b_a, const bf16* ST, const float* ng_ret, const float* ng_gla, bf16* O, int tid) {
+__device__ __forceinline__ void attn_pass_c(LAS unsigned char* lds, int u, const RawIn& R, const bf16* proj, const bf16* ST, const float* ng_ret, const float* ng_gla, bf16* O, int tid) {
     const UnitInfo I = unit_info(u); const int lane = tid & 63, w = tid >> 6;
     LAS float* BS = (LAS float*)(lds + L_BS); LAS float* RED = (LAS float*)(lds + L_RED);
-    attn_compute_b(lds, I, proj, w_a2, b_a, tid);
+    const int it_o = w & 3, vh = w >> 2, i_o = 16 * it_o + (lane & 15);
+    bf16x8 stf[2][4]; v2u gv[4]; f32x4 g4[4];
+    { const bf16* STu = ST + (size_t)u * 8192;
+#pragma unroll
+      for (int kk = 0; kk < 2; ++kk)
+#pragma unroll
+          for (int a = 0; a < 4; ++a) stf[kk][a] = *(const bf16x8*)(STu + (16 * (4 * vh + a) + (lane & 15)) * 64 + 32 * kk + 8 * (lane >> 4));
+      const float* ng = (I.gla ? ng_gla : ng_ret) + 128 * I.h; const bf16* grow = proj + (I.m0 + i_o) * LDP + I.gcol;
+#pragma unroll
+      for (int a = 0; a < 4; ++a) { const int v0 = 16 * (4 * vh + a) + 4 * (lane >> 4); gv[a] = *(const v2u*)(grow + v0); g4[a] = *(const f32x4*)(ng + v0); } }
+    attn_compute_b(lds, I, R, tid);
     {
         const int j = tid >> 3, g = tid & 7;
         float qlo[4], qhi[4], klo[4], khi[4];
-        load_qk8(proj + (I.m0 + j) * LDP + I.qcol + 4 * g, qlo, qhi);
-        load_qk8(proj + (I.m0 + j) * LDP + I.kcol + 4 * g, klo, khi);
-        if (!I.gla) { const float* tp = tab + ((size_t)(I.n * CH + j) * 32 + 4 * g) * 2; rotary8(tp, qlo, qhi); rotary8(tp, klo, khi);
+        unpack8(R.q0, R.q1, qlo, qhi); unpack8(R.k0, R.k1, klo, khi);
+        if (!I.gla) { rotary8(R.t0, R.t1, qlo, qhi); rotary8(R.t0, R.t1, klo, khi);
 #pragma unroll
             for (int e = 0; e < 4; ++e) { klo[e] *= 0.125f; khi[e] *= 0.125f; } }
         else {
@@ -502,8 +563,8 @@
         ST8(L_QP, qp); ST8(L_QM, qm); ST8(L_KP, kp); ST8(L_KM, km); ST8(L_QE, qe);
 #undef ST8
     }
-    stage_vt(lds, I, proj, tid);
-    __syncthreads();
+    stage_vt(lds, R, tid);
+    LBAR();
     {
         const int jt = w & 3;
 #pragma unroll
@@ -520,41 +581,35 @@
             *(LAS v2u*)(lds + L_PS + i * PB + j0 * 2) = (v2u){pk2(s[0], s[1]), pk2(s[2], s[3])};
         }
     }
-    __syncthreads();
+    LBAR();
     {
-        const int it = w & 3, vh = w >> 2; const bf16* STu = ST + (size_t)u * 8192;
         f32x4 acc[4];
 #pragma unroll
         for (int a = 0; a < 4; ++a) acc[a] = (f32x4){0.f, 0.f, 0.f, 0.f};
 #pragma unroll
         for (int kk = 0; kk < 2; ++kk) {
-            const bf16x8 y1 = frag_plain(lds + L_PS, it, kk, lane), y2 = frag_plain(lds + L_QE, it, kk, lane);
+            const bf16x8 y1 = frag_plain(lds + L_PS, it_o, kk, lane), y2 = frag_plain(lds + L_QE, it_o, kk, lane);
 #pragma unroll
             for (int a = 0; a < 4; ++a) { const int vt = 4 * vh + a;
-                const bf16x8 x2 = *(const bf16x8*)(STu + (16 * vt + (lane & 15)) * 64 + 32 * kk + 8 * (lane >> 4));
                 acc[a] = MFMA16(frag_swz(lds + L_VT, vt, kk, lane), y1, acc[a]);
-                acc[a] = MFMA16(x2, y2, acc[a]); }
+                acc[a] = MFMA16(stf[kk][a], y2, acc[a]); }
         }
         float ss = 0.f;
 #pragma unroll
         for (int a = 0; a < 4; ++a) ss += (acc[a].x * acc[a].x + acc[a].y * acc[a].y) + (acc[a].z * acc[a].z + acc[a].w * acc[a].w);
         ss += __shfl_xor(ss, 16); ss += __shfl_xor(ss, 32);
-        const int i = 16 * it + (lane & 15);
-        if ((lane >> 4) == 0) RED[i * 2 + vh] = ss;
-        __syncthreads();
-        const float r = 1.0f / sqrtf((RED[i * 2] + RED[i * 2 + 1]) * (1.f / 128.f) + RMS_EPS);
-        const float* ng = (I.gla ? ng_gla : ng_ret) + 128 * I.h;
-        const bf16* grow = proj + (I.m0 + i) * LDP + I.gcol; bf16* orow = O + (I.m0 + i) * D + I.ocol;
+        if ((lane >> 4) == 0) RED[i_o * 2 + vh] = ss;
+        LBAR();
+        const float r = 1.0f / sqrtf((RED[i_o * 2] + RED[i_o * 2 + 1]) * (1.f / 128.f) + RMS_EPS);
+        bf16* orow = O + (I.m0 + i_o) * D + I.ocol;
 #pragma unroll
         for (int a = 0; a < 4; ++a) { const int v0 = 16 * (4 * vh + a) + 4 * (lane >> 4);
-            const v2u gv = *(const v2u*)(grow + v0); const f32x4 g4 = *(const f32x4*)(ng + v0);
-            const float o0 = acc[a].x * r * g4.x * silu_f(bflo(gv.x)), o1 = acc[a].y * r * g4.y * silu_f(bfhi(gv.x)), o2 = acc[a].z * r * g4.z * silu_f(bflo(gv.y)), o3 = acc[a].w * r * g4.w * silu_f(bfhi(gv.y));
+            const float o0 = acc[a].x * r * g4[a].x * silu_f(bflo(gv[a].x)), o1 = acc[a].y * r * g4[a].y * silu_f(bfhi(gv[a].x)), o2 = acc[a].z * r * g4[a].z * silu_f(bflo(gv[a].y)), o3 = acc[a].w * r * g4[a].w * silu_f(bfhi(gv[a].y));
             *(v2u*)(orow + v0) = (v2u){pk2(o0, o1), pk2(o2, o3)}; }
     }
 }
-
 struct Args { const float* in[17]; float* out; unsigned char* ws; int ph_lo, ph_hi; };
-constexpr int N_PHASES = 13;
+constexpr int N_PHASES = 11;
 __global__ void __launch_bounds__(NTHR, 2) fwd_kernel(Args a) {
     extern __shared__ __attribute__((aligned(16))) unsigned char lds_raw[];
     LAS unsigned char* lds = (LAS unsigned char*)lds_raw;
@@ -570,7 +625,7 @@
     float* out = a.out;
     bf16 *Wgu1 = (bf16*)(ws + WS_WGU1), *Wd1 = (bf16*)(ws + WS_WD1), *Win = (bf16*)(ws + WS_WIN), *Wout = (bf16*)(ws + WS_WOUT), *Wgu2 = (bf16*)(ws + WS_WGU2), *Wd2 = (bf16*)(ws + WS_WD2);
     float* TAB = (float*)(ws + WS_TAB); float* DEC = (float*)(ws + WS_DEC); bf16* H = (bf16*)(ws + WS_H); bf16* STb = (bf16*)(ws + WS_ST);
-    bf16* PROJ = (bf16*)(ws + WS_PROJ); bf16* ACT = (bf16*)(ws + WS_ACT); float* KV = (float*)(ws + WS_KV); bf16* Ob = (bf16*)(ws + WS_O);
+    bf16* PROJ = (bf16*)(ws + WS_PROJ); bf16* ACT = (bf16*)(ws + WS_ACT); float* KV = (float*)(ws + WS_KV); bf16* Ob = (bf16*)(ws + WS_O); float* PART1 = (float*)(ws + WS_PART1); float* PART2 = (float*)(ws + WS_PART2);
     const int lo = a.ph_lo, hi = a.ph_hi;
     if (tid < 16) ((LAS unsigned*)(lds + 131072))[tid + 0] = 0u;
     if (tid < 32) ((LAS unsigned*)(lds + 131072))[tid + 16] = 0u;
@@ -590,10 +645,10 @@
             if (r < I_G) { transpose_item(ffn1_wg, D, FF, Wgu1, FF / 32, 1, scr, r, lane); continue; } r -= I_G;
             if (r < I_G) { transpose_item(ffn1_wu, D, FF, Wgu1, FF / 32, 2, scr, r, lane); continue; } r -= I_G;
             if (r < I_D) { transpose_item(ffn1_wd, FF, D, Wd1, D / 32, 0, scr, r, lane); continue; } r -= I_D;
-            if (r < I_G) { transpose_item(ffn2_wg, D, FF, Wgu2, FF / 32, 1, scr, r, lane); continue; } r -= I_G;
-            if (r < I_G) { transpose_item(ffn2_wu, D, FF, Wgu2, FF / 32, 2, scr, r, lane); continue; } r -= I_G;
+            if (r < I_G) { transpose_item(ffn2_wg, D, FF, Wgu2, FF / 32, 1, scr, r, lane, ffn2_g); continue; } r -= I_G;
+            if (r < I_G) { transpose_item(ffn2_wu, D, FF, Wgu2, FF / 32, 2, scr, r, lane, ffn2_g); continue; } r -= I_G;
             if (r < I_D) { transpose_item(ffn2_wd, FF, D, Wd2, D / 32, 0, scr, r, lane); continue; } r -= I_D;
-            if (r < I_IN) { transpose_item(w_in, D, INW, Win, 97, 0, scr, r, lane); continue; } r -= I_IN;
+            if (r < I_IN) { transpose_item(w_in, D, INW, Win, 97, 0, scr, r, lane, mix_g); continue; } r -= I_IN;
             transpose_item(w_out, D, D, Wout, D / 32, 0, scr, r, lane);
         }
         { v4u* z = (v4u*)(Win + (size_t)3104 * D); const long nz = (long)(LDP - 3104) * D * 2 / 16; for (long i = gt; i < nz; i += NGT) z[i] = (v4u){0u, 0u, 0u, 0u}; }
@@ -603,20 +658,24 @@
         for (int m = gw; m < M; m += NGW) norm_row_bf16(x + (size_t)m * D, ffn1_g, H + (size_t)m * D, lane);
     }
     SEAM(0);
-    if (IN(1)) { pg8::Gemm g{H, Wgu1, M, NGU, D}; pg8::StaticOrder S; S.init(M, NGU, G, bx); EpiSwiGLU E{ACT, FF};
-        pg8::gemm_phase<EpiSwiGLU, pg8::StaticOrder, PG8_ALIGN, PG8_SP2>(lds, g, S, E); }
+    if (IN(1)) { pg8::Gemm g{H, Wgu1, M, NGU, D}; pg8::StaticOrder S; S.init(M, NGU, G, bx); EpiSwiGLU<false> E{ACT, FF, nullptr};
+        pg8::gemm_phase<EpiSwiGLU<false>, pg8::StaticOrder, PG8_ALIGN, PG8_SP2>(lds, g, S, E); }
     SEAM(1);
-    if (IN(2)) { pg8::Gemm g{ACT, Wd1, M, D, FF}; pg8::StaticOrder S; S.init(M, D, G, bx); EpiResid E{x, out, D, 0.5f};
-        pg8::gemm_phase<EpiResid, pg8::StaticOrder, PG8_ALIGN, PG8_SP2>(lds, g, S, E); }
+    if (IN(2)) { pg8::Gemm g{ACT, Wd1, M, D, FF}; pg8::StaticOrder S; S.init(M, D, G, bx); typedef EpiResid<true, WS_H, WS_PART1> Ep; Ep E{x, out, ws, 0.5f};
+        pg8::gemm_phase<Ep, pg8::StaticOrder, PG8_ALIGN, PG8_SP2>(lds, g, S, E); }
     SEAM(2);
-    if (IN(3)) { for (int m = gw; m < M; m += NGW) norm_row_bf16(out + (size_t)m * D, mix_g, H + (size_t)m * D, lane); }
+    if (IN(3)) { pg8::Gemm g{H, Win, M, LDP, D}; pg8::StaticOrder S; S.init(M, LDP, G, bx); fill_rstd(lds, S, PART1, tid); EpiProj E{PROJ, LDP, (const LAS float*)(lds + RS_OFF)};
+        pg8::gemm_phase<EpiProj, pg8::StaticOrder, PG8_ALIGN, PG8_SP2>(lds, g, S, E); }
     SEAM(3);
-    if (IN(4)) { pg8::Gemm g{H, Win, M, LDP, D}; pg8::StaticOrder S; S.init(M, LDP, G, bx); pg8::EpiBf16<0> E{PROJ, LDP, nullptr, 0, 0, 1.f};
-        pg8::gemm_phase<pg8::EpiBf16<0>, pg8::StaticOrder, PG8_ALIGN, PG8_SP2>(lds, g, S, E); }
+    if (IN(4) && bx < NUNITS) {
+        RawIn cur; attn_load<false>(cur, bx, PROJ, TAB, w_a2, b_a, tid);
+        __builtin_amdgcn_s_waitcnt(0x0F70);
+        for (int u = bx; u < NUNITS; u += G) { RawIn nxt; attn_load<false>(nxt, (u + G < NUNITS) ? u + G : u, PROJ, TAB, w_a2, b_a, tid);
+            attn_pass_a(lds, u, cur, KV, DEC, tid);
+            __builtin_amdgcn_sched_barrier(0); __builtin_amdgcn_s_waitcnt(0x4F70); __builtin_amdgcn_sched_barrier(0); cur = nxt; }
+    }
     SEAM(4);
-    if (IN(5)) { for (int u = bx; u < NUNITS; u += G) attn_pass_a(lds, u, PROJ, TAB, w_a2, b_a, KV, DEC, tid); }
-    SEAM(5);
-    if (IN(6)) {
+    if (IN(5)) {
         for (long e2 = gt; e2 < (long)BATCH * 8 * 4096; e2 += NGT) {
             const int bh = (int)(e2 >> 12), el = (int)(e2 & 4095) * 2, k = el & 63;
             float r0 = 0.f, r1 = 0.f;
@@ -629,21 +688,25 @@
             }
         }
     }
+    SEAM(5);
+    if (IN(6) && bx < NUNITS) {
+        RawIn cur; attn_load<true>(cur, bx, PROJ, TAB, w_a2, b_a, tid);
+        __builtin_amdgcn_s_waitcnt(0x0F70);
+        for (int u = bx; u < NUNITS; u += G) { RawIn nxt; attn_load<true>(nxt, (u + G < NUNITS) ? u + G : u, PROJ, TAB, w_a2, b_a, tid);
+            attn_pass_c(lds, u, cur, PROJ, STb, ret_ng, gla_ng, Ob, tid);
+            __builtin_amdgcn_sched_barrier(0); __builtin_amdgcn_s_waitcnt(0x0F74); __builtin_amdgcn_sched_barrier(0); cur = nxt; }
+    }
     SEAM(6);
-    if (IN(7)) { for (int u = bx; u < NUNITS; u += G) attn_pass_c(lds, u, PROJ, TAB, w_a2, b_a, STb, ret_ng, gla_ng, Ob, tid); }
+    if (IN(7)) { pg8::Gemm g{Ob, Wout, M, D, D}; pg8::StaticOrder S; S.init(M, D, G, bx); typedef EpiResid<true, WS_H, WS_PART2> Ep; Ep E{out, out, ws, 1.0f};
+        pg8::gemm_phase<Ep, pg8::StaticOrder, PG8_ALIGN, PG8_SP2>(lds, g, S, E); }
     SEAM(7);
-    if (IN(8)) { pg8::Gemm g{Ob, Wout, M, D, D}; pg8::StaticOrder S; S.init(M, D, G, bx); EpiResid E{out, out, D, 1.0f};
-        pg8::gemm_phase<EpiResid, pg8::StaticOrder, PG8_ALIGN, PG8_SP2>(lds, g, S, E); }
+    if (IN(8)) { pg8::Gemm g{H, Wgu2, M, NGU, D}; pg8::StaticOrder S; S.init(M, NGU, G, bx); fill_rstd(lds, S, PART2, tid); EpiSwiGLU<true> E{ACT, FF, (const LAS float*)(lds + RS_OFF)};
+        pg8::gemm_phase<EpiSwiGLU<true>, pg8::StaticOrder, PG8_ALIGN, PG8_SP2>(lds, g, S, E); }
     SEAM(8);
-    if (IN(9)) { for (int m = gw; m < M; m += NGW) norm_row_bf16(out + (size_t)m * D, ffn2_g, H + (size_t)m * D, lane); }
+    if (IN(9)) { pg8::Gemm g{ACT, Wd2, M, D, FF}; pg8::StaticOrder S; S.init(M, D, G, bx); typedef EpiResid<false, 0, 0> Ep; Ep E{out, out, ws, 0.5f};
+        pg8::gemm_phase<Ep, pg8::StaticOrder, PG8_ALIGN, PG8_SP2>(lds, g, S, E); }
     SEAM(9);
-    if (IN(10)) { pg8::Gemm g{H, Wgu2, M, NGU, D}; pg8::StaticOrder S; S.init(M, NGU, G, bx); EpiSwiGLU E{ACT, FF};
-        pg8::gemm_phase<EpiSwiGLU, pg8::StaticOrder, PG8_ALIGN, PG8_SP2>(lds, g, S, E); }
-    SEAM(10);
-    if (IN(11)) { pg8::Gemm g{ACT, Wd2, M, D, FF}; pg8::StaticOrder S; S.init(M, D, G, bx); EpiResid E{out, out, D, 0.5f};
-        pg8::gemm_phase<EpiResid, pg8::StaticOrder, PG8_ALIGN, PG8_SP2>(lds, g, S, E); }
-    SEAM(11);
-    if (IN(12)) { for (int m = gw; m < M; m += NGW) norm_row_f32(out + (size_t)m * D, fin_g, lane); }
+    if (IN(10)) { for (int m = gw; m < M; m += NGW) norm_row_f32(out + (size_t)m * D, fin_g, lane); }
 #undef IN
 #undef SEAM
 }
```

Measured after the change: 974.4 us. Within noise of the previous version (-0.3%).
